# Kernel tuning notes

Hardware: AMD Instinct MI355X
Metric: run time of the kernel (lower is better)

## Reference

```python
"""Hybrid decoder layer (Hymba-style parallel head groups) over all positions at once.

Each layer:
  u = RMSNorm(h)
  one combined input projection of u -> columns partitioned into
    mLSTM group (4 heads): q, k (short causal conv + SiLU), v, output gate o, input gate i, forget gate f
    dilated sliding-window attention group (8 heads): q, k, v (QK-norm + rotary)
  mLSTM: chunkwise-parallel matrix memory with exponential input gate, sigmoid forget gate, max stabiliser
  attention: every head evaluates the three causal dilated patterns (128,1),(512,4),(2048,16);
             the three outputs are combined per position weighted by their softmax denominators
  concat(mLSTM heads, attention heads) -> one output projection -> residual
  u2 = RMSNorm(h); SwiGLU FFN -> residual

Inputs: x (BATCH, SEQ, D_MODEL) float32 plus per-layer parameters stacked over DEPTH.
Output: (BATCH, SEQ, D_MODEL).
"""
import jax
import jax.numpy as jnp
from jax import lax
import numpy as np

D_MODEL = 2048
BATCH = 2
SEQ = 4096
DEPTH = 1

M_HEADS = 4
A_HEADS = 8
M_V_DIM = D_MODEL // 2 // M_HEADS
M_QK_DIM = M_V_DIM // 2
A_HEAD_DIM = D_MODEL // 2 // A_HEADS
M_CHUNK = 64
CONV_WIDTH = 4
GATE_CAP = 15.0
ATTN_PATTERNS = ((128, 1), (512, 4), (2048, 16))
ROPE_THETA = 10000.0
NORM_EPS = 1e-6
D_FF = ((8 * D_MODEL + 3 * 256 - 1) // (3 * 256)) * 256
M_QK_WIDTH = M_HEADS * M_QK_DIM
M_V_WIDTH = M_HEADS * M_V_DIM
A_WIDTH = A_HEADS * A_HEAD_DIM
MIX_WIDTH = M_V_WIDTH + A_WIDTH
SPLIT_SIZES = (M_QK_WIDTH, M_QK_WIDTH, M_V_WIDTH, M_V_WIDTH, M_HEADS, M_HEADS, A_WIDTH, A_WIDTH, A_WIDTH)
IN_WIDTH = 2 * M_QK_WIDTH + 2 * M_V_WIDTH + 2 * M_HEADS + 3 * A_WIDTH


def rms_norm(x, w):
    xf = x.astype(jnp.float32)
    y = xf * lax.rsqrt(jnp.mean(xf * xf, axis=-1, keepdims=True) + NORM_EPS)
    return y * w.astype(jnp.float32)


def to_heads(t, n_heads):
    b, s, _ = t.shape
    return t.reshape(b, s, n_heads, -1).transpose(0, 2, 1, 3)


def from_heads(t):
    b, h, s, d = t.shape
    return t.transpose(0, 2, 1, 3).reshape(b, s, h * d)


def soft_cap(z):
    return GATE_CAP * jnp.tanh(z / GATE_CAP)


def causal_short_conv(x, w, b):
    k_width = w.shape[0]
    s = x.shape[1]
    xp = jnp.pad(x, ((0, 0), (k_width - 1, 0), (0, 0)))
    y = b
    for j in range(k_width):
        y = y + w[j] * xp[:, j:j + s]
    return y


def rope_tables(s, dim):
    inv_freq = ROPE_THETA ** (-jnp.arange(0, dim, 2, dtype=jnp.float32) / dim)
    ang = jnp.arange(s, dtype=jnp.float32)[:, None] * inv_freq[None, :]
    return jnp.cos(ang), jnp.sin(ang)


def apply_rope(x, cos, sin):
    half = x.shape[-1] // 2
    x1, x2 = x[..., :half], x[..., half:]
    return jnp.concatenate([x1 * cos - x2 * sin, x2 * cos + x1 * sin], axis=-1)


def mlstm_chunkwise(q, k, v, i_pre, f_pre):
    """q,k (B,H,S,Dk), v (B,H,S,Dv), i_pre/f_pre (B,H,S) -> h (B,H,S,Dv), all float32."""
    b, h, s, dk = q.shape
    dv = v.shape[-1]
    L = M_CHUNK
    nc = s // L
    q = q.reshape(b, h, nc, L, dk) * (dk ** -0.5)
    k = k.reshape(b, h, nc, L, dk)
    v = v.reshape(b, h, nc, L, dv)
    log_i = i_pre.reshape(b, h, nc, L)
    log_f = jax.nn.log_sigmoid(f_pre).reshape(b, h, nc, L)
    cum_f = jnp.cumsum(log_f, axis=-1)
    g = cum_f[..., -1]
    a = g[..., None] - cum_f + log_i
    m_loc = jnp.max(a, axis=-1)
    w_state = jnp.exp(a - m_loc[..., None])
    kv_c = jnp.einsum('bhcl,bhcld,bhcle->bhcde', w_state, k, v)
    n_c = jnp.einsum('bhcl,bhcld->bhcd', w_state, k)

    def step(carry, inp):
        c_st, n_st, m_st = carry
        kv, nn, ml, gg = inp
        m_new = jnp.maximum(gg + m_st, ml)
        s_old = jnp.exp(gg + m_st - m_new)
        s_new = jnp.exp(ml - m_new)
        c_new = s_old[..., None, None] * c_st + s_new[..., None, None] * kv
        n_new = s_old[..., None] * n_st + s_new[..., None] * nn
        return (c_new, n_new, m_new), (c_st, n_st, m_st)

    init = (jnp.zeros((b, h, dk, dv), jnp.float32), jnp.zeros((b, h, dk), jnp.float32),
            jnp.zeros((b, h), jnp.float32))
    xs = (jnp.moveaxis(kv_c, 2, 0), jnp.moveaxis(n_c, 2, 0), jnp.moveaxis(m_loc, 2, 0), jnp.moveaxis(g, 2, 0))
    _, (c_prev, n_prev, m_prev) = lax.scan(step, init, xs)
    c_prev = jnp.moveaxis(c_prev, 0, 2)
    n_prev = jnp.moveaxis(n_prev, 0, 2)
    m_prev = jnp.moveaxis(m_prev, 0, 2)

    causal = jnp.tril(jnp.ones((L, L), dtype=bool))
    d_log = cum_f[..., :, None] - cum_f[..., None, :] + log_i[..., None, :]
    d_log = jnp.where(causal, d_log, -jnp.inf)
    inter_log = cum_f + m_prev[..., None]
    m_t = jnp.maximum(inter_log, jnp.max(d_log, axis=-1))
    p_intra = jnp.exp(d_log - m_t[..., None])
    w_inter = jnp.exp(inter_log - m_t)
    s_qk = jnp.einsum('bhctd,bhcsd->bhcts', q, k) * p_intra
    num = (w_inter[..., None] * jnp.einsum('bhctd,bhcde->bhcte', q, c_prev)
           + jnp.einsum('bhcts,bhcse->bhcte', s_qk, v))
    den = w_inter * jnp.einsum('bhctd,bhcd->bhct', q, n_prev) + jnp.sum(s_qk, axis=-1)
    out = num / jnp.maximum(jnp.abs(den), jnp.exp(-m_t))[..., None]
    return out.reshape(b, h, s, dv)


def dilated_window_attention(q, k, v, window, dilation):
    """Causal: query t attends to t, t-d, ..., t-window. q,k,v (B,H,S,Dh) float32.
    Returns output (B,H,S,Dh) and log softmax denominator (B,H,S)."""
    b, h, s, dh = q.shape
    w_sub = window // dilation
    L = s // dilation
    nb = -(-L // w_sub)
    lp = nb * w_sub

    def to_sub(t):
        t = t.reshape(b, h, L, dilation, dh).transpose(0, 1, 3, 2, 4)
        return jnp.pad(t, ((0, 0), (0, 0), (0, 0), (0, lp - L), (0, 0)))

    def band(t):
        t = jnp.pad(t, ((0, 0), (0, 0), (0, 0), (w_sub, 0), (0, 0))).reshape(b, h, dilation, nb + 1, w_sub, dh)
        return jnp.concatenate([t[:, :, :, :-1], t[:, :, :, 1:]], axis=4)

    qb = to_sub(q).reshape(b, h, dilation, nb, w_sub, dh)
    kb = band(to_sub(k))
    vb = band(to_sub(v))
    scores = jnp.einsum('bhrnqd,bhrnkd->bhrnqk', qb, kb) * (dh ** -0.5)
    qi = jnp.arange(w_sub)[:, None]
    kj = jnp.arange(2 * w_sub)[None, :]
    blk = jnp.arange(nb)[:, None, None]
    dist = qi + w_sub - kj
    valid = (dist >= 0) & (dist <= w_sub) & (blk * w_sub + kj - w_sub >= 0)
    scores = jnp.where(valid, scores, -jnp.inf)
    m = jnp.max(scores, axis=-1, keepdims=True)
    p = jnp.exp(scores - m)
    den = jnp.sum(p, axis=-1)
    o = jnp.einsum('bhrnqk,bhrnkd->bhrnqd', p, vb) / den[..., None]
    lse = m[..., 0] + jnp.log(den)
    o = o.reshape(b, h, dilation, lp, dh)[:, :, :, :L].transpose(0, 1, 3, 2, 4).reshape(b, h, s, dh)
    lse = lse.reshape(b, h, dilation, lp)[:, :, :, :L].transpose(0, 1, 3, 2).reshape(b, h, s)
    return o, lse


def setup_inputs(seed: int = 0) -> dict:
    key = jax.random.key(seed)
    ks = jax.random.split(key, 20)
    f32 = jnp.float32

    def nrm(k, shape, scale):
        return jax.random.normal(k, shape, f32) * scale

    return {
        "x": nrm(ks[0], (BATCH, SEQ, D_MODEL), 1.0),
        "norm1_w": 1.0 + nrm(ks[1], (DEPTH, D_MODEL), 0.02),
        "w_in": nrm(ks[2], (DEPTH, D_MODEL, IN_WIDTH), D_MODEL ** -0.5),
        "conv_w": nrm(ks[3], (DEPTH, CONV_WIDTH, 2 * M_QK_WIDTH), CONV_WIDTH ** -0.5),
        "conv_b": nrm(ks[4], (DEPTH, 2 * M_QK_WIDTH), 0.01),
        "igate_b": nrm(ks[5], (DEPTH, M_HEADS), 0.1),
        "fgate_b": jnp.linspace(3.0, 6.0, M_HEADS, dtype=f32) + nrm(ks[6], (DEPTH, M_HEADS), 0.1),
        "q_norm_w": 1.0 + nrm(ks[7], (DEPTH, A_HEAD_DIM), 0.02),
        "k_norm_w": 1.0 + nrm(ks[8], (DEPTH, A_HEAD_DIM), 0.02),
        "mlstm_norm_w": 1.0 + nrm(ks[9], (DEPTH, M_HEADS, M_V_DIM), 0.02),
        "attn_norm_w": 1.0 + nrm(ks[10], (DEPTH, A_HEADS, A_HEAD_DIM), 0.02),
        "w_out": nrm(ks[11], (DEPTH, MIX_WIDTH, D_MODEL), MIX_WIDTH ** -0.5),
        "norm2_w": 1.0 + nrm(ks[12], (DEPTH, D_MODEL), 0.02),
        "w_gate": nrm(ks[13], (DEPTH, D_MODEL, D_FF), D_MODEL ** -0.5),
        "w_up": nrm(ks[14], (DEPTH, D_MODEL, D_FF), D_MODEL ** -0.5),
        "w_down": nrm(ks[15], (DEPTH, D_FF, D_MODEL), D_FF ** -0.5),
    }


def reference(x, norm1_w, w_in, conv_w, conv_b, igate_b, fgate_b, q_norm_w, k_norm_w,
              mlstm_norm_w, attn_norm_w, w_out, norm2_w, w_gate, w_up, w_down):
    dtype = x.dtype
    s = x.shape[1]
    cos, sin = rope_tables(s, A_HEAD_DIM)
    split_points = np.cumsum(SPLIT_SIZES)[:-1].tolist()
    h = x
    for l in range(DEPTH):
        u = rms_norm(h, norm1_w[l]).astype(dtype)
        proj = jnp.matmul(u, w_in[l]).astype(jnp.float32)
        mq, mk, mv, mo, mi, mf, aq, ak, av = jnp.split(proj, split_points, axis=-1)

        qk = jax.nn.silu(causal_short_conv(jnp.concatenate([mq, mk], axis=-1),
                                           conv_w[l].astype(jnp.float32), conv_b[l].astype(jnp.float32)))
        mq, mk = qk[..., :M_QK_WIDTH], qk[..., M_QK_WIDTH:]
        i_pre = soft_cap(mi + igate_b[l].astype(jnp.float32)).transpose(0, 2, 1)
        f_pre = soft_cap(mf + fgate_b[l].astype(jnp.float32)).transpose(0, 2, 1)
        hm = mlstm_chunkwise(to_heads(mq, M_HEADS), to_heads(mk, M_HEADS), to_heads(mv, M_HEADS), i_pre, f_pre)
        hm = rms_norm(hm, mlstm_norm_w[l][:, None, :])
        hm = from_heads(hm) * jax.nn.sigmoid(mo)

        qa = apply_rope(rms_norm(to_heads(aq, A_HEADS), q_norm_w[l]), cos, sin)
        ka = apply_rope(rms_norm(to_heads(ak, A_HEADS), k_norm_w[l]), cos, sin)
        va = to_heads(av, A_HEADS)
        outs = []
        lses = []
        for window, dilation in ATTN_PATTERNS:
            o_p, lse_p = dilated_window_attention(qa, ka, va, window, dilation)
            outs.append(o_p)
            lses.append(lse_p)
        alpha = jax.nn.softmax(jnp.stack(lses, axis=0), axis=0)
        ha = jnp.einsum('pbhs,pbhsd->bhsd', alpha, jnp.stack(outs, axis=0))
        ha = from_heads(rms_norm(ha, attn_norm_w[l][:, None, :]))

        mix = jnp.concatenate([hm, ha], axis=-1).astype(dtype)
        h = h + jnp.matmul(mix, w_out[l])

        u2 = rms_norm(h, norm2_w[l]).astype(dtype)
        ff = jax.nn.silu(jnp.matmul(u2, w_gate[l])) * jnp.matmul(u2, w_up[l])
        h = h + jnp.matmul(ff, w_down[l])
    return h.astype(dtype)
```

## Files before the change

### kernel.hip

```cpp
#include <hip/hip_runtime.h>
#include <cstdio>
#include <cstdint>

#define LAS __attribute__((address_space(3)))
#define GAS __attribute__((address_space(1)))
typedef unsigned short bf16;
typedef short bf16x8 __attribute__((ext_vector_type(8)));
typedef short s16x4 __attribute__((ext_vector_type(4)));
typedef float f32x4 __attribute__((ext_vector_type(4)));
typedef float f32x2 __attribute__((ext_vector_type(2)));
typedef unsigned u32x4 __attribute__((ext_vector_type(4)));
typedef unsigned u32x2 __attribute__((ext_vector_type(2)));
typedef __bf16 bf16x2_t __attribute__((ext_vector_type(2)));

constexpr int BATCH = 2, SEQ = 4096, DM = 2048, MTOK = BATCH * SEQ;
constexpr int INW = 6152, NPROJ = 6144, DFF = 5632, NGU = 2 * DFF;
constexpr int PC_MQ = 0, PC_MK = 512, PC_MO = 1024, PC_MV = 2048, PC_AQ = 3072, PC_AK = 4096, PC_AV = 5120;
constexpr float NORM_EPS = 1e-6f;
constexpr int NWAVES = 8;

constexpr size_t MiB = 1u << 20;
constexpr size_t WS_CTL = 0, CTL_ZERO_BYTES = 32 * 1024;
constexpr size_t WS_GLI = 1 * MiB;
constexpr size_t WS_GLF = WS_GLI + 128 * 1024;
constexpr size_t WS_SUMSQ = WS_GLF + 128 * 1024;
constexpr size_t WS_MSC = WS_SUMSQ + 32 * 1024;
constexpr size_t WS_NC = WS_MSC + 8 * 1024;
constexpr size_t WS_COS = 2 * MiB, WS_SIN = 3 * MiB;
constexpr size_t WS_WIN = 6 * MiB;
constexpr size_t WS_KV = 6 * MiB;
constexpr size_t WS_U = 30 * MiB;
constexpr size_t WS_PROJ = 62 * MiB;
constexpr size_t WS_WOUT = 158 * MiB;
constexpr size_t WS_WGU = 166 * MiB;
constexpr size_t WS_WDN = 210 * MiB;
constexpr size_t WS_OP0 = 38 * MiB;
constexpr size_t WS_OP1 = 232 * MiB;
constexpr size_t WS_PL0 = 248 * MiB, WS_PL1 = WS_PL0 + 256 * 1024;
constexpr size_t WS_END = 249 * MiB;
constexpr int CW_BAR = 4096;

constexpr int RING_BYTES = 131072;
constexpr int MISC_OFF = 147456 - 256;
constexpr int LDS_BYTES = 147456;

__device__ __forceinline__ unsigned cvtpk(float lo, float hi) { f32x2 v = {lo, hi}; bf16x2_t b = __builtin_convertvector(v, bf16x2_t); return __builtin_bit_cast(unsigned, b); }
__device__ __forceinline__ float bf_lo(unsigned w) { return __uint_as_float(w << 16); }
__device__ __forceinline__ float bf_hi(unsigned w) { return __uint_as_float(w & 0xffff0000u); }
__device__ __forceinline__ void unpack8(u32x4 w, float* f) { f[0] = bf_lo(w.x); f[1] = bf_hi(w.x); f[2] = bf_lo(w.y); f[3] = bf_hi(w.y); f[4] = bf_lo(w.z); f[5] = bf_hi(w.z); f[6] = bf_lo(w.w); f[7] = bf_hi(w.w); }
__device__ __forceinline__ u32x4 pack8(const float* f) { u32x4 w; w.x = cvtpk(f[0], f[1]); w.y = cvtpk(f[2], f[3]); w.z = cvtpk(f[4], f[5]); w.w = cvtpk(f[6], f[7]); return w; }
#define DPP_MOV_F(v, ctrl) __uint_as_float((unsigned)__builtin_amdgcn_mov_dpp((int)__float_as_uint(v), (ctrl), 0xf, 0xf, true))
__device__ __forceinline__ float row16_sum(float v) { v += DPP_MOV_F(v, 0xB1); v += DPP_MOV_F(v, 0x4E); v += DPP_MOV_F(v, 0x124); v += DPP_MOV_F(v, 0x128); return v; }
__device__ __forceinline__ float x16_sum(float v) { const auto r = __builtin_amdgcn_permlane16_swap(__float_as_uint(v), __float_as_uint(v), false, false); return __uint_as_float(r[0]) + __uint_as_float(r[1]); }
__device__ __forceinline__ float x32_sum(float v) { const auto r = __builtin_amdgcn_permlane32_swap(__float_as_uint(v), __float_as_uint(v), false, false); return __uint_as_float(r[0]) + __uint_as_float(r[1]); }
__device__ __forceinline__ float x16_max(float v) { const auto r = __builtin_amdgcn_permlane16_swap(__float_as_uint(v), __float_as_uint(v), false, false); return fmaxf(__uint_as_float(r[0]), __uint_as_float(r[1])); }
__device__ __forceinline__ float x32_max(float v) { const auto r = __builtin_amdgcn_permlane32_swap(__float_as_uint(v), __float_as_uint(v), false, false); return fmaxf(__uint_as_float(r[0]), __uint_as_float(r[1])); }
__device__ __forceinline__ float xg_sum(float v) { return x32_sum(x16_sum(v)); }
__device__ __forceinline__ float xg_max(float v) { return x32_max(x16_max(v)); }
__device__ __forceinline__ float wave_sum(float v) { return xg_sum(row16_sum(v)); }
__device__ __forceinline__ float wave_max(float v) {
#pragma unroll
    for (int o = 1; o < 64; o <<= 1) v = fmaxf(v, __shfl_xor(v, o));
    return v;
}
__device__ __forceinline__ s16x4 vtr(const LAS unsigned char* p) { return __builtin_bit_cast(s16x4, __builtin_amdgcn_ds_read_tr16_b64_v4i16((LAS s16x4*)p)); }
__device__ __forceinline__ bf16x8 cat4(s16x4 a, s16x4 b) { return (bf16x8){a[0], a[1], a[2], a[3], b[0], b[1], b[2], b[3]}; }
#define LDS_WAIT() asm volatile("s_waitcnt lgkmcnt(0)" ::: "memory")
#define VM_WAIT() asm volatile("s_waitcnt vmcnt(0)" ::: "memory")
#define SBAR() __builtin_amdgcn_sched_barrier(0)
#define MFMA16(a, b, c) __builtin_amdgcn_mfma_f32_16x16x32_bf16((a), (b), (c), 0, 0, 0)

namespace pg8 {
constexpr int BM = 256, BK = 64, HALF = 128, HTB = HALF * BK * 2, STAGE_BYTES = 8 * HTB, NXCD = 8, WGM = 8;
__host__ __device__ __forceinline__ int lds_byte(int r, int c) { const int st = (r >> 4) * 2 + (c >> 5), rr = r & 15, cc = c & 31, ob = rr * 64 + cc * 2; return st * 1024 + (ob ^ (((ob >> 9) & 1) << 5)); }
__host__ __device__ __forceinline__ void stage_rc(int b, int& R, int& C) { const int st = b / 1024, sb = b % 1024, swz = sb ^ (((sb >> 9) & 1) << 5); R = (st >> 1) * 16 + swz / 64; C = (st & 1) * 32 + (swz % 64) / 2; }
__host__ __device__ __forceinline__ int perm32(int rho) { const int n = rho >> 4, i = rho & 15; return 8 * (i >> 2) + 4 * n + (i & 3); }
struct Unit { int pm, pn, ord; };
struct Gemm { const bf16* A; const bf16* Bt; int M, N, K, lda; };
struct StaticOrder {
    int nM, nN, nwg, G, c;
    __device__ void init(int M, int N, int G_, int c_) { nM = M / BM; nN = N / BM; nwg = nM * nN; G = G_; c = c_; }
    __device__ bool next(int i, Unit& u) const {
        const long L = (long)i * G + c; if (L >= nwg) return false; u.ord = i;
        int wgid = (int)L; { const int q = nwg / NXCD, r = nwg % NXCD, xcd = wgid % NXCD, off = wgid / NXCD; wgid = (xcd < r ? xcd * (q + 1) : r * (q + 1) + (xcd - r) * q) + off; }
        const int nig = WGM * nN, gid = wgid / nig, fm = gid * WGM, gsz = (nM - fm) < WGM ? (nM - fm) : WGM;
        u.pm = fm + ((wgid % nig) % gsz); u.pn = (wgid % nig) / gsz; return true;
    }
};
struct EpiBf16 {
    static constexpr bool PERM = true, HAS_INIT = false;
    bf16* O; int ldc;
    __device__ __forceinline__ void operator()(const f32x4 (&acc)[2][2][4][2], const Unit& u, int wr, int wc, int fr, int fq) const {
        const int row0 = u.pm * BM + wr * 64 + fr, col0 = u.pn * BM + wc * 32 + 8 * fq;
#pragma unroll
        for (int ai = 0; ai < 2; ++ai)
#pragma unroll
            for (int m = 0; m < 4; ++m) { bf16* rowp = O + (size_t)(row0 + ai * HALF + m * 16) * ldc + col0;
#pragma unroll
                for (int bj = 0; bj < 2; ++bj) { const f32x4 v0 = acc[ai][bj][m][0], v1 = acc[ai][bj][m][1];
                    u32x4 w; w.x = cvtpk(v0[0], v0[1]); w.y = cvtpk(v0[2], v0[3]); w.z = cvtpk(v1[0], v1[1]); w.w = cvtpk(v1[2], v1[3]);
                    *(u32x4*)(rowp + bj * HALF) = w; } }
    }
};
struct EpiRes1 {
    static constexpr bool PERM = false, HAS_INIT = true;
    const float* xres; float* out; bf16* h1b; float* sumsq; int ldc; bool dry;
    __device__ __forceinline__ void init(f32x4 (&acc)[2][2][4][2], const Unit& u, int wr, int wc, int fr, int fq) const {
        const int col0 = u.pn * BM + wc * 32 + 4 * fq;
#pragma unroll
        for (int ai = 0; ai < 2; ++ai)
#pragma unroll
            for (int m = 0; m < 4; ++m) { const size_t off = (size_t)(u.pm * BM + ai * HALF + wr * 64 + m * 16 + fr) * ldc + col0;
#pragma unroll
                for (int bj = 0; bj < 2; ++bj)
#pragma unroll
                    for (int n = 0; n < 2; ++n) acc[ai][bj][m][n] = __builtin_nontemporal_load((const f32x4*)(xres + off + bj * HALF + n * 16)); }
    }
    __device__ __forceinline__ void operator()(const f32x4 (&acc)[2][2][4][2], const Unit& u, int wr, int wc, int fr, int fq) const {
        const int col0 = u.pn * BM + wc * 32 + 4 * fq;
#pragma unroll
        for (int ai = 0; ai < 2; ++ai)
#pragma unroll
            for (int m = 0; m < 4; ++m) { const int row = u.pm * BM + ai * HALF + wr * 64 + m * 16 + fr; const size_t off = (size_t)row * ldc + col0; float ss = 0.f;
#pragma unroll
                for (int bj = 0; bj < 2; ++bj)
#pragma unroll
                    for (int n = 0; n < 2; ++n) { const size_t o2 = off + bj * HALF + n * 16; const f32x4 h = acc[ai][bj][m][n];
                        u32x2 w; w.x = cvtpk(h[0], h[1]); w.y = cvtpk(h[2], h[3]); if (!dry) { *(u32x2*)(h1b + o2) = w; }
                        ss += (h[0] * h[0] + h[1] * h[1]) + (h[2] * h[2] + h[3] * h[3]); }
                ss = xg_sum(ss);
                if (fq == 0 && !dry) atomicAdd(sumsq + row, ss); }
    }
};
struct EpiSwiGLU {
    static constexpr bool PERM = true, HAS_INIT = false;
    bf16* O; int ldc; const LAS float* rsl; const float* sumsq;
    __device__ __forceinline__ void operator()(const f32x4 (&acc)[2][2][4][2], const Unit& u, int wr, int wc, int fr, int fq) const {
        const int col0 = u.pn * HALF + wc * 32 + 8 * fq;
#pragma unroll
        for (int ai = 0; ai < 2; ++ai)
#pragma unroll
            for (int m = 0; m < 4; ++m) { const int rl = ai * HALF + wr * 64 + m * 16 + fr; const int row = u.pm * BM + rl;
                const float rs = (u.ord < 8) ? rsl[u.ord * 256 + rl] : __builtin_amdgcn_rsqf(sumsq[row] * (1.0f / DM) + NORM_EPS);
                float f[8];
#pragma unroll
                for (int n = 0; n < 2; ++n)
#pragma unroll
                    for (int j = 0; j < 4; ++j) { const float g = acc[ai][0][m][n][j] * rs, up = acc[ai][1][m][n][j] * rs; f[n * 4 + j] = g * __builtin_amdgcn_rcpf(1.0f + __expf(-g)) * up; }
                *(u32x4*)(O + (size_t)row * ldc + col0) = pack8(f); }
    }
};
struct EpiRes2 {
    static constexpr bool PERM = false, HAS_INIT = true;
    const bf16* h1b; float* out; int ldc; bool dry;
    __device__ __forceinline__ void init(f32x4 (&acc)[2][2][4][2], const Unit& u, int wr, int wc, int fr, int fq) const {
        const int col0 = u.pn * BM + wc * 32 + 4 * fq;
#pragma unroll
        for (int ai = 0; ai < 2; ++ai)
#pragma unroll
            for (int m = 0; m < 4; ++m) { const size_t off = (size_t)(u.pm * BM + ai * HALF + wr * 64 + m * 16 + fr) * ldc + col0;
#pragma unroll
                for (int bj = 0; bj < 2; ++bj)
#pragma unroll
                    for (int n = 0; n < 2; ++n) { const u32x2 w = __builtin_nontemporal_load((const u32x2*)(h1b + off + bj * HALF + n * 16)); acc[ai][bj][m][n] = (f32x4){bf_lo(w.x), bf_hi(w.x), bf_lo(w.y), bf_hi(w.y)}; } }
    }
    __device__ __forceinline__ void operator()(const f32x4 (&acc)[2][2][4][2], const Unit& u, int wr, int wc, int fr, int fq) const {
        const int col0 = u.pn * BM + wc * 32 + 4 * fq;
#pragma unroll
        for (int ai = 0; ai < 2; ++ai)
#pragma unroll
            for (int m = 0; m < 4; ++m) { const size_t off = (size_t)(u.pm * BM + ai * HALF + wr * 64 + m * 16 + fr) * ldc + col0;
#pragma unroll
                for (int bj = 0; bj < 2; ++bj)
#pragma unroll
                    for (int n = 0; n < 2; ++n) { if (!dry) __builtin_nontemporal_store(acc[ai][bj][m][n], (f32x4*)(out + off + bj * HALF + n * 16)); } }
    }
};

template <class Epi, bool ALIGN_EPI>
__device__ __forceinline__ void gemm_phase(LAS unsigned char* lds, const Gemm g, const StaticOrder& S, const Epi& E) {
    int tid = threadIdx.x; asm volatile("" : "+v"(tid));
    const int wid = __builtin_amdgcn_readfirstlane(tid >> 6), lane = tid & 63, wr = wid >> 2, wc = wid & 3, fr = lane & 15, fq = lane >> 4;
    const int K = g.K, nt = K / BK;
    unsigned voffA[2], voffB[2];
#pragma unroll
    for (int i = 0; i < 2; ++i) { int R, C; stage_rc(tid * 16 + i * 8192, R, C); const int Rb = Epi::PERM ? ((R & ~31) + perm32(R & 31)) : R;
        voffA[i] = (unsigned)(R * g.lda + C) * 2u; voffB[i] = (unsigned)(Rb * K + C) * 2u; }
    const size_t kstep = (size_t)(BK * 2);
    const size_t hstepA = (size_t)HALF * g.lda * 2, hstepB = (size_t)HALF * K * 2;
    const size_t tstepA = 2 * hstepA, tstepB = 2 * hstepB;
    const unsigned ldsw = (unsigned)wid * 1024u;
    const int aoff = lds_byte(wr * 64 + fr, fq * 8), boff = lds_byte(wc * 32 + fr, fq * 8);
#define PG8_SA(b, h) (((b) * 2 + (h)) * HTB)
#define PG8_SB(b, h) ((4 + (b) * 2 + (h)) * HTB)
#define PG8_STAGE(bufoff, gbase, voff) do { _Pragma("unroll") for (int _i = 0; _i < 2; ++_i) \
        __builtin_amdgcn_global_load_lds((const unsigned*)((const char*)(gbase) + (voff)[_i]), (LAS unsigned*)(lds + (bufoff) + ldsw + _i * 8192), 16, 0, 0); } while (0)
#define PG8_LDA(dst, b, h) do { _Pragma("unroll") for (int m = 0; m < 4; ++m) _Pragma("unroll") for (int k = 0; k < 2; ++k) dst[m][k] = *(const LAS bf16x8*)(lds + PG8_SA(b, h) + aoff + m * 2048 + k * 1024); } while (0)
#define PG8_LDB(dst, b, h) do { _Pragma("unroll") for (int n = 0; n < 2; ++n) _Pragma("unroll") for (int k = 0; k < 2; ++k) dst[n][k] = *(const LAS bf16x8*)(lds + PG8_SB(b, h) + boff + n * 2048 + k * 1024); } while (0)
#define PG8_MMA(ai, bj, At, Bt) do { __builtin_amdgcn_s_setprio(1); _Pragma("unroll") for (int m = 0; m < 4; ++m) _Pragma("unroll") for (int n = 0; n < 2; ++n) _Pragma("unroll") for (int k = 0; k < 2; ++k) \
        acc[ai][bj][m][n] = __builtin_amdgcn_mfma_f32_16x16x32_bf16(Bt[n][k], At[m][k], acc[ai][bj][m][n], 0, 0, 0); __builtin_amdgcn_s_setprio(0); } while (0)
#define PG8_WAIT_V(n) asm volatile("s_waitcnt vmcnt(" #n ")" ::: "memory")
#define PG8_WAIT_L(n) asm volatile("s_waitcnt lgkmcnt(" #n ")" ::: "memory")
#define PG8_BAR __builtin_amdgcn_s_barrier()
#define PG8_SCHED __builtin_amdgcn_sched_barrier(0)
    Unit cur, nxt; int ui = 0;
    if (!S.next(0, cur)) return;
    f32x4 acc[2][2][4][2];
    if constexpr (Epi::HAS_INIT) { E.init(acc, cur, wr, wc, fr, fq); }
    else {
#pragma unroll
    for (int a = 0; a < 2; ++a)
#pragma unroll
        for (int b = 0; b < 2; ++b)
#pragma unroll
            for (int m = 0; m < 4; ++m)
#pragma unroll
                for (int n = 0; n < 2; ++n) acc[a][b][m][n] = (f32x4){0.f, 0.f, 0.f, 0.f};
    }
    bf16x8 At[4][2], B0[2][2], B1[2][2];
    const char* cA = (const char*)g.A + (size_t)cur.pm * tstepA; const char* cB = (const char*)g.Bt + (size_t)cur.pn * tstepB;
    PG8_STAGE(PG8_SB(0, 0), cB, voffB); PG8_STAGE(PG8_SB(0, 1), cB + hstepB, voffB); PG8_STAGE(PG8_SA(0, 0), cA, voffA); PG8_STAGE(PG8_SA(0, 1), cA + hstepA, voffA);
    if (wr == 1) PG8_BAR;
    PG8_WAIT_V(2); PG8_BAR;
    PG8_STAGE(PG8_SB(1, 0), cB + kstep, voffB); PG8_STAGE(PG8_SA(1, 0), cA + kstep, voffA); PG8_STAGE(PG8_SB(1, 1), cB + hstepB + kstep, voffB);
    PG8_WAIT_V(6); PG8_BAR;
    for (;;) {
        const bool has_next = S.next(ui + 1, nxt);
        const char* nA = has_next ? (const char*)g.A + (size_t)nxt.pm * tstepA : cA; const char* nB = has_next ? (const char*)g.Bt + (size_t)nxt.pn * tstepB : cB;
        for (int t = 0; t < nt; t += 2) {
            const bool last = (t == nt - 2);
            const char* a1 = cA + (size_t)(t + 1) * kstep;
            const char* a2 = last ? nA : cA + (size_t)(t + 2) * kstep; const char* b2 = last ? nB : cB + (size_t)(t + 2) * kstep;
            const char* a3 = a2 + kstep; const char* b3 = b2 + kstep;
            PG8_LDB(B0, 0, 0); PG8_LDB(B1, 0, 1); PG8_SCHED; PG8_LDA(At, 0, 0); PG8_STAGE(PG8_SA(1, 1), a1 + hstepA, voffA);
            PG8_WAIT_V(8); PG8_WAIT_L(0); PG8_BAR; PG8_MMA(0, 0, At, B0); PG8_MMA(0, 1, At, B1); PG8_BAR; PG8_SCHED;
            PG8_LDA(At, 0, 1); PG8_STAGE(PG8_SB(0, 0), b2, voffB); PG8_STAGE(PG8_SB(0, 1), b2 + hstepB, voffB); PG8_STAGE(PG8_SA(0, 0), a2, voffA);
            PG8_WAIT_V(8); PG8_WAIT_L(0); PG8_BAR; PG8_MMA(1, 0, At, B0); PG8_MMA(1, 1, At, B1); PG8_BAR; PG8_SCHED;
            PG8_LDB(B0, 1, 0); PG8_LDB(B1, 1, 1); PG8_SCHED; PG8_LDA(At, 1, 0); PG8_STAGE(PG8_SA(0, 1), a2 + hstepA, voffA);
            PG8_WAIT_V(8); PG8_WAIT_L(0); PG8_BAR; PG8_MMA(0, 0, At, B0); PG8_MMA(0, 1, At, B1); PG8_BAR; PG8_SCHED;
            PG8_LDA(At, 1, 1); PG8_STAGE(PG8_SB(1, 0), b3, voffB); PG8_STAGE(PG8_SB(1, 1), b3 + hstepB, voffB); PG8_STAGE(PG8_SA(1, 0), a3, voffA);
            PG8_WAIT_V(8); PG8_WAIT_L(0); PG8_BAR; PG8_MMA(1, 0, At, B0); PG8_MMA(1, 1, At, B1); PG8_BAR; PG8_SCHED;
        }
        if constexpr (ALIGN_EPI) { if (wr == 0) PG8_BAR; }
        E(acc, cur, wr, wc, fr, fq);
        if (!has_next) break;
        if constexpr (Epi::HAS_INIT) { E.init(acc, nxt, wr, wc, fr, fq); }
        else {
#pragma unroll
        for (int a = 0; a < 2; ++a)
#pragma unroll
            for (int b = 0; b < 2; ++b)
#pragma unroll
                for (int m = 0; m < 4; ++m)
#pragma unroll
                    for (int n = 0; n < 2; ++n) acc[a][b][m][n] = (f32x4){0.f, 0.f, 0.f, 0.f};
        }
        cur = nxt; cA = nA; cB = nB; ++ui;
        if constexpr (ALIGN_EPI) { if (wr == 1) PG8_BAR; }
    }
    PG8_WAIT_V(0);
    if constexpr (!ALIGN_EPI) { if (wr == 0) PG8_BAR; }
    PG8_BAR;
#undef PG8_SA
#undef PG8_SB
#undef PG8_STAGE
#undef PG8_LDA
#undef PG8_LDB
#undef PG8_MMA
#undef PG8_WAIT_V
#undef PG8_WAIT_L
#undef PG8_BAR
#undef PG8_SCHED
}
}

#define XB_TMO      128
#define XB_XCNT(j)  (256  + 64 * (j))
#define XB_XSUB(j)  (1280 + 64 * (j))
#define XB_XGEN(j)  (2304 + 64 * (j))
#define XB_TOP      3328
#define XB_TOPGEN   3392
#define XCD_BAR_WORDS 3456
#define XB_SPIN_CAP (1u << 18)
__device__ __forceinline__ unsigned xb_ld(unsigned* p)              { return __hip_atomic_load(p, __ATOMIC_RELAXED, __HIP_MEMORY_SCOPE_AGENT); }
__device__ __forceinline__ unsigned xb_add(unsigned* p, unsigned v) { return __hip_atomic_fetch_add(p, v, __ATOMIC_RELAXED, __HIP_MEMORY_SCOPE_AGENT); }
__device__ __forceinline__ unsigned xb_xcc_id() { return (unsigned)__builtin_amdgcn_s_getreg((3 << 11) | 20) & 0xFu; }
#define XB_SPIN(cond, bar) do { unsigned _sp = 0; while (cond) { __builtin_amdgcn_s_sleep(1); \
    if ((++_sp & 255u) == 0u) { if (xb_ld(&(bar)[XB_TMO])) break; if (_sp > XB_SPIN_CAP) { atomicAdd(&(bar)[XB_TMO], 1u); break; } } } } while (0)
struct XcdBarrier { unsigned* bar; unsigned x; volatile LAS unsigned* st; };
__device__ __forceinline__ XcdBarrier xcd_barrier_post(unsigned* bar, volatile LAS unsigned* st) {
    XcdBarrier b; b.bar = bar; b.x = xb_xcc_id(); b.st = st;
    if (threadIdx.x == 0) (void)xb_add(&bar[XB_XCNT(b.x)], 1u);
    return b;
}
__device__ __forceinline__ void xcd_barrier_complete(unsigned* bar, unsigned x, unsigned& nloc, unsigned& nx) {
    const unsigned G = gridDim.x * gridDim.y * gridDim.z;
    unsigned sum, cnt, mine, sp = 0u;
    for (;;) {
        sum = 0u; cnt = 0u; mine = 0u;
#pragma unroll
        for (unsigned j = 0; j < 16; ++j) { const unsigned c = xb_ld(&bar[XB_XCNT(j)]); sum += c; cnt += (c > 0u) ? 1u : 0u; mine = (j == x) ? c : mine; }
        if (sum == G) break;
        __builtin_amdgcn_s_sleep(1);
        if ((++sp & 255u) == 0u) { if (xb_ld(&bar[XB_TMO])) break; if (sp > XB_SPIN_CAP) { atomicAdd(&bar[XB_TMO], 1u); break; } }
    }
    nloc = mine > 0u ? mine : 1u; nx = cnt > 0u ? cnt : 1u;
}
__device__ __forceinline__ void xcd_barrier(const XcdBarrier& b) {
    asm volatile("s_waitcnt vmcnt(0)" ::: "memory");
    __syncthreads();
    if (threadIdx.x == 0) {
        unsigned* bar = b.bar;
        __builtin_amdgcn_s_waitcnt(0);
        unsigned nloc = b.st[0], nx = b.st[1];
        if (nloc == 0u) { xcd_barrier_complete(bar, b.x, nloc, nx); b.st[0] = nloc; b.st[1] = nx; }
        const unsigned old = xb_add(&bar[XB_XSUB(b.x)], 1u);
        const unsigned gen = old / nloc;
        if (old + 1u == (gen + 1u) * nloc) {
            __builtin_amdgcn_fence(__ATOMIC_RELEASE, "agent");
            asm volatile("s_waitcnt vmcnt(0)" ::: "memory");
            const unsigned og = xb_add(&bar[XB_TOP], 1u);
            const unsigned tg = og / nx;
            if (og + 1u == (tg + 1u) * nx) xb_add(&bar[XB_TOPGEN], 1u);
            else XB_SPIN(xb_ld(&bar[XB_TOPGEN]) == tg, bar);
            __builtin_amdgcn_fence(__ATOMIC_ACQUIRE, "agent");
            xb_add(&bar[XB_XGEN(b.x)], 1u);
            asm volatile("s_waitcnt vmcnt(0)" ::: "memory");
        } else {
            XB_SPIN(xb_ld(&bar[XB_XGEN(b.x)]) == gen, bar);
            __builtin_amdgcn_fence(__ATOMIC_ACQUIRE, "agent");
            asm volatile("s_waitcnt vmcnt(0)" ::: "memory");
        }
    }
    __syncthreads();
}

struct Args {
    const float* x; const float* norm1_w; const float* w_in; const float* conv_w; const float* conv_b; const float* igate_b; const float* fgate_b;
    const float* q_norm_w; const float* k_norm_w; const float* mlstm_norm_w; const float* attn_norm_w; const float* w_out; const float* norm2_w;
    const float* w_gate; const float* w_up; const float* w_down;
    float* out; unsigned char* ws; int dry; int pad;
};

struct TItem { const float* W; bf16* WT; const float* kscale; int ldw, K, nsrc0, ndst0, k0, kperm; };
__device__ __forceinline__ void titem_load(const TItem& t, f32x4 (&v)[8], float (&ks)[8], const float* ksafe, int lane) {
    const float* src = t.W + (size_t)t.k0 * t.ldw + t.nsrc0 + (lane & 7) * 4;
    const float* kp = (t.kscale ? t.kscale : ksafe) + t.k0 + (lane >> 3);
#pragma unroll
    for (int i = 0; i < 8; ++i) { const int kk = 8 * i + (lane >> 3); const int kr = t.kperm ? (32 * (kk >> 5) + 16 * ((kk >> 2) & 1) + 4 * ((kk >> 3) & 3) + (kk & 3)) : kk;
        v[i] = __builtin_nontemporal_load((const f32x4*)(src + (size_t)kr * t.ldw)); ks[i] = kp[8 * i]; }
}
__device__ __forceinline__ void titem_finish(const TItem& t, const f32x4 (&v)[8], const float (&ks)[8], LAS float* scr, int lane) {
#pragma unroll
    for (int i = 0; i < 8; ++i) { const int kk = 8 * i + (lane >> 3); const float sc = t.kscale ? ks[i] : 1.0f; LAS float* d = scr + kk * 33 + (lane & 7) * 4;
        d[0] = v[i][0] * sc; d[1] = v[i][1] * sc; d[2] = v[i][2] * sc; d[3] = v[i][3] * sc; }
    LDS_WAIT(); asm volatile("" ::: "memory");
    const int c = lane & 7;
#pragma unroll
    for (int j = 0; j < 4; ++j) { const int n = (lane >> 3) + 8 * j; const LAS float* s = scr + (8 * c) * 33 + n;
        u32x4 o; o.x = cvtpk(s[0 * 33], s[1 * 33]); o.y = cvtpk(s[2 * 33], s[3 * 33]); o.z = cvtpk(s[4 * 33], s[5 * 33]); o.w = cvtpk(s[6 * 33], s[7 * 33]);
        *(u32x4*)(t.WT + (size_t)(t.ndst0 + n) * t.K + t.k0 + 8 * c) = o; }
    LDS_WAIT(); asm volatile("" ::: "memory");
}
__device__ __forceinline__ int win_src_col(int nd) {
    if (nd < 1024) return nd;
    if (nd < 2048) return nd + 1024;
    if (nd < 3072) return nd - 1024;
    return nd + 8;
}


__device__ __forceinline__ float scan_add64(float v, int lane) {
#pragma unroll
    for (int o = 1; o < 64; o <<= 1) { const float t = __shfl_up(v, o); if (lane >= o) v += t; }
    return v;
}
__device__ __forceinline__ float scan_max64(float v, int lane) {
#pragma unroll
    for (int o = 1; o < 64; o <<= 1) { const float t = __shfl_up(v, o); if (lane >= o) v = fmaxf(v, t); }
    return v;
}
__device__ __forceinline__ void conv_issue(const bf16* proj, int b, int c, int col0, int tid, u32x4 (&raw)[2][4]) {
    const int rr = tid >> 4, cc = (tid & 15) * 8;
#pragma unroll
    for (int half = 0; half < 2; ++half)
#pragma unroll
        for (int j = 0; j < 4; ++j) { const int tt = c * 64 + rr + 32 * half - 3 + j; const int ttc = tt < 0 ? 0 : tt;
            raw[half][j] = *(const u32x4*)(proj + (size_t)(b * SEQ + ttc) * NPROJ + col0 + cc); }
}
template <bool ROWW>
__device__ __forceinline__ void conv_finish(const u32x4 (&raw)[2][4], const float* conv_w, const float* conv_b, int c, int ch0, float rscale, float wlane, LAS unsigned char* tile, int tid) {
    const int rr = tid >> 4, cc = (tid & 15) * 8;
    float w[4][8], bb[8];
#pragma unroll
    for (int j = 0; j < 4; ++j) { const f32x4 w0 = *(const f32x4*)(conv_w + j * 1024 + ch0 + cc), w1 = *(const f32x4*)(conv_w + j * 1024 + ch0 + cc + 4);
        w[j][0] = w0[0]; w[j][1] = w0[1]; w[j][2] = w0[2]; w[j][3] = w0[3]; w[j][4] = w1[0]; w[j][5] = w1[1]; w[j][6] = w1[2]; w[j][7] = w1[3]; }
    { const f32x4 b0 = *(const f32x4*)(conv_b + ch0 + cc), b1 = *(const f32x4*)(conv_b + ch0 + cc + 4);
      bb[0] = b0[0]; bb[1] = b0[1]; bb[2] = b0[2]; bb[3] = b0[3]; bb[4] = b1[0]; bb[5] = b1[1]; bb[6] = b1[2]; bb[7] = b1[3]; }
#pragma unroll
    for (int half = 0; half < 2; ++half) {
        const int l = rr + 32 * half, t = c * 64 + l;
        float y[8];
#pragma unroll
        for (int e = 0; e < 8; ++e) y[e] = bb[e];
#pragma unroll
        for (int j = 0; j < 4; ++j) { const bool inb = (t - 3 + j) >= 0; u32x4 rz = raw[half][j];
            rz.x = inb ? rz.x : 0u; rz.y = inb ? rz.y : 0u; rz.z = inb ? rz.z : 0u; rz.w = inb ? rz.w : 0u;
            float x[8]; unpack8(rz, x);
#pragma unroll
            for (int e = 0; e < 8; ++e) y[e] += w[j][e] * x[e]; }
        float sc = rscale;
        if (ROWW) sc *= __shfl(wlane, l);
#pragma unroll
        for (int e = 0; e < 8; ++e) y[e] = y[e] * __builtin_amdgcn_rcpf(1.0f + __expf(-y[e])) * sc;
        *(LAS u32x4*)(tile + l * 288 + cc * 2) = pack8(y);
    }
}
__device__ __forceinline__ void v_issue(const bf16* proj, int b, int c, int h, int tid, u32x4 (&vv)[4]) {
#pragma unroll
    for (int p = 0; p < 4; ++p) { const int row = p * 16 + (tid >> 5), ch = tid & 31;
        vv[p] = *(const u32x4*)(proj + (size_t)(b * SEQ + c * 64 + row) * NPROJ + PC_MV + h * 256 + ch * 8); }
}
__device__ __forceinline__ void v_store(const u32x4 (&vv)[4], LAS unsigned char* tile, int tid) {
#pragma unroll
    for (int p = 0; p < 4; ++p) { const int row = p * 16 + (tid >> 5), ch = tid & 31;
        *(LAS u32x4*)(tile + row * 544 + ch * 16) = vv[p]; }
}

__device__ __forceinline__ void q_prep(const bf16* qrow, const float* rcos, const float* rsin, const float* qnw, int tq, int g, bf16x8 (&qf)[4]) {
    float q[4][8]; float ss = 0.f;
#pragma unroll
    for (int ks = 0; ks < 4; ++ks) { const u32x4 raw = *(const u32x4*)(qrow + 32 * ks + 8 * g); unpack8(raw, q[ks]);
#pragma unroll
        for (int e = 0; e < 8; ++e) ss += q[ks][e] * q[ks][e]; }
    ss = xg_sum(ss);
    const float rq = __builtin_amdgcn_rsqf(ss * (1.0f / 128.0f) + NORM_EPS);
#pragma unroll
    for (int ks = 0; ks < 2; ++ks) {
        const int c0 = 32 * ks + 8 * g;
#pragma unroll
        for (int e4 = 0; e4 < 2; ++e4) {
            const f32x4 cs = *(const f32x4*)(rcos + tq * 64 + c0 + 4 * e4), sn = *(const f32x4*)(rsin + tq * 64 + c0 + 4 * e4);
            const f32x4 w1 = *(const f32x4*)(qnw + c0 + 4 * e4), w2 = *(const f32x4*)(qnw + 64 + c0 + 4 * e4);
#pragma unroll
            for (int e = 0; e < 4; ++e) { const float y1 = q[ks][4 * e4 + e] * rq * w1[e], y2 = q[ks + 2][4 * e4 + e] * rq * w2[e];
                q[ks][4 * e4 + e] = y1 * cs[e] - y2 * sn[e]; q[ks + 2][4 * e4 + e] = y2 * cs[e] + y1 * sn[e]; }
        }
    }
#pragma unroll
    for (int ks = 0; ks < 4; ++ks) { const u32x4 w = pack8(q[ks]); qf[ks] = __builtin_bit_cast(bf16x8, w); }
}
struct AUnit { int b, h, d, r, n; bf16* po0; float* pl0; };
template <bool FINAL>
__device__ __forceinline__ void attn_pair(bf16* proj, const float* rcos, const float* rsin, const float* qnw, float mref, const float* anw, const AUnit& ua, const AUnit& ub,
                                          LAS unsigned char* lds_all, bf16* po1, float* pl1, int tid_in, bool dry) {
    int tid = tid_in; asm volatile("" : "+v"(tid));
    const int lane = tid & 63, wave = __builtin_amdgcn_readfirstlane(tid >> 6);
    const int team = wave >> 2, w4 = wave & 3;
    const int b = team ? ub.b : ua.b, h = team ? ub.h : ua.h, d = team ? ub.d : ua.d, r = team ? ub.r : ua.r, n = team ? ub.n : ua.n;
    bf16* po0 = team ? ub.po0 : ua.po0; float* pl0 = team ? ub.pl0 : ua.pl0;
    LAS unsigned char* lds = lds_all + team * 36864;
    const int j = lane & 15, g = lane >> 4, qp = j >> 2, p = lane & 3;
    const int tt = tid & 255, srow = tt >> 4, sch = tt & 15;
    const bf16* kcol = proj + (size_t)b * SEQ * NPROJ + PC_AK + h * 128 + sch * 8;
    const bf16* vcol = kcol + (PC_AV - PC_AK);
    const int kt0 = (n == 0) ? 4 : 0;
    const int sub0 = 128 * (n - 1) + srow;
    u32x4 rk[2][2], rv[2][2];
#define AT_ISSUE(set, t) do { const int tc_ = ((t) < 8) ? (t) : 7; _Pragma("unroll") for (int hh_ = 0; hh_ < 2; ++hh_) { const size_t tok_ = (size_t)((sub0 + 32 * tc_ + 16 * hh_) * d + r); \
        rk[set][hh_] = *(const u32x4*)(kcol + tok_ * NPROJ); rv[set][hh_] = *(const u32x4*)(vcol + tok_ * NPROJ); } } while (0)
#define AT_WRITE(set, t) do { LAS unsigned char* Kn_ = lds + ((t) & 1) * 18432; _Pragma("unroll") for (int hh_ = 0; hh_ < 2; ++hh_) { \
        *(LAS u32x4*)(Kn_ + (srow + 16 * hh_) * 288 + sch * 16) = rk[set][hh_]; *(LAS u32x4*)(Kn_ + 9216 + (srow + 16 * hh_) * 288 + sch * 16) = rv[set][hh_]; } } while (0)
#define WG_BAR() do { asm volatile("s_waitcnt lgkmcnt(0)" ::: "memory"); __builtin_amdgcn_s_barrier(); asm volatile("" ::: "memory"); } while (0)
    AT_ISSUE(0, kt0); AT_ISSUE(1, kt0 + 1);
    bf16x8 qf[2][4]; int qi[2]; int tq[2];
    const int G0 = w4, G1 = 7 - w4;
    qi[0] = 16 * G0 + j; qi[1] = 16 * G1 + j; tq[0] = (128 * n + qi[0]) * d + r; tq[1] = (128 * n + qi[1]) * d + r;
    const int lo0 = G0 >> 1, lo1 = G1 >> 1;
#pragma unroll
    for (int gi = 0; gi < 2; ++gi) { const bf16* qrow = proj + (size_t)(b * SEQ + tq[gi]) * NPROJ + PC_AQ + h * 128 + 8 * g;
#pragma unroll
        for (int ks = 0; ks < 4; ++ks) qf[gi][ks] = *(const bf16x8*)(qrow + 32 * ks); }
    AT_WRITE(0, kt0);
    for (int kb_ = 0; kb_ < kt0; ++kb_) WG_BAR();
    WG_BAR();
    float l_run[2] = {0.f, 0.f};
    f32x4 o[2][8];
    if (FINAL) {
#pragma unroll
        for (int gi = 0; gi < 2; ++gi) { const size_t trow = (size_t)(b * SEQ + tq[gi]);
            const float l0 = pl0[trow * 8 + h], l1 = pl1[trow * 8 + h];
            const float a0 = __builtin_amdgcn_exp2f(l0 - mref), a1 = __builtin_amdgcn_exp2f(l1 - mref);
            l_run[gi] = (g == 0) ? a0 + a1 : 0.f;
            const bf16* p0 = po0 + trow * 1024 + h * 128 + g * 8; const bf16* p1 = po1 + trow * 1024 + h * 128 + g * 8;
#pragma unroll
            for (int np = 0; np < 4; ++np) { const u32x4 x0 = *(const u32x4*)(p0 + 32 * np), x1 = *(const u32x4*)(p1 + 32 * np); float f0[8], f1[8]; unpack8(x0, f0); unpack8(x1, f1);
#pragma unroll
                for (int e = 0; e < 4; ++e) { o[gi][2 * np][e] = a0 * f0[e] + a1 * f1[e]; o[gi][2 * np + 1][e] = a0 * f0[4 + e] + a1 * f1[4 + e]; } }
        }
    } else {
#pragma unroll
        for (int gi = 0; gi < 2; ++gi)
#pragma unroll
            for (int nf = 0; nf < 8; ++nf) o[gi][nf] = (f32x4){0.f, 0.f, 0.f, 0.f};
    }
    const float SC = 0.08838834764831845f * 1.4426950408889634f;
    const float nmref = -mref;
#define AT_SM(gi, kt, s0, s1) do { \
                float x[8]; float ps = 0.f; \
                _Pragma("unroll") for (int e = 0; e < 8; ++e) { const int kj = 32 * (kt) + 16 * (e >> 2) + 4 * g + (e & 3); const float sv = (e < 4) ? s0[e & 3] : s1[e & 3]; \
                    const bool valid = (kj >= qi[gi]) && (kj <= qi[gi] + 128); \
                    const float pe = __builtin_amdgcn_exp2f(__builtin_fmaf(sv, SC, nmref)); \
                    x[e] = valid ? pe : 0.f; ps += x[e]; } \
                l_run[gi] += ps; \
                const u32x4 pw = pack8(x); pb[gi] = __builtin_bit_cast(bf16x8, pw); } while (0)
#define AT_ONE(gi, kt) do { \
            f32x4 sA = {0.f, 0.f, 0.f, 0.f}, sB = {0.f, 0.f, 0.f, 0.f}; \
            _Pragma("unroll") for (int ks = 0; ks < 4; ++ks) { \
                const bf16x8 k0 = *(const LAS bf16x8*)(Kt + j * 288 + (32 * ks + 8 * g) * 2), k1 = *(const LAS bf16x8*)(Kt + (16 + j) * 288 + (32 * ks + 8 * g) * 2); \
                sA = MFMA16(k0, qf[gi][ks], sA); sB = MFMA16(k1, qf[gi][ks], sB); } \
            bf16x8 pb[2]; AT_SM(gi, kt, sA, sB); \
            _Pragma("unroll") for (int nf = 0; nf < 8; ++nf) { \
                const s16x4 a0 = vtr(Vt + (4 * g + qp) * 288 + (16 * nf + 4 * p) * 2), a1 = vtr(Vt + (16 + 4 * g + qp) * 288 + (16 * nf + 4 * p) * 2); \
                o[gi][nf] = MFMA16(cat4(a0, a1), pb[gi], o[gi][nf]); } } while (0)
#define AT_STEP(kt, setn, setw) do { \
        LAS unsigned char* Kt = lds + ((kt) & 1) * 18432; LAS unsigned char* Vt = Kt + 9216; \
        AT_ISSUE(setn, (kt) + 2); \
        const bool act0 = (kt) >= lo0 && (kt) <= lo0 + 4, act1 = (kt) >= lo1 && (kt) <= lo1 + 4; \
        if (act0 && act1) { \
            f32x4 sA[2], sB[2]; sA[0] = (f32x4){0.f, 0.f, 0.f, 0.f}; sA[1] = sA[0]; sB[0] = sA[0]; sB[1] = sA[0]; \
            _Pragma("unroll") for (int ks = 0; ks < 4; ++ks) { \
                const bf16x8 k0 = *(const LAS bf16x8*)(Kt + j * 288 + (32 * ks + 8 * g) * 2), k1 = *(const LAS bf16x8*)(Kt + (16 + j) * 288 + (32 * ks + 8 * g) * 2); \
                sA[0] = MFMA16(k0, qf[0][ks], sA[0]); sB[0] = MFMA16(k1, qf[0][ks], sB[0]); sA[1] = MFMA16(k0, qf[1][ks], sA[1]); sB[1] = MFMA16(k1, qf[1][ks], sB[1]); } \
            bf16x8 pb[2]; \
            AT_SM(0, kt, sA[0], sB[0]); AT_SM(1, kt, sA[1], sB[1]); \
            _Pragma("unroll") for (int nf = 0; nf < 8; ++nf) { \
                const s16x4 a0 = vtr(Vt + (4 * g + qp) * 288 + (16 * nf + 4 * p) * 2), a1 = vtr(Vt + (16 + 4 * g + qp) * 288 + (16 * nf + 4 * p) * 2); \
                const bf16x8 vf = cat4(a0, a1); \
                o[0][nf] = MFMA16(vf, pb[0], o[0][nf]); o[1][nf] = MFMA16(vf, pb[1], o[1][nf]); } \
        } else if (act0) { AT_ONE(0, kt); } else if (act1) { AT_ONE(1, kt); } \
        if ((kt) + 1 < 8) AT_WRITE(setw, (kt) + 1); \
        WG_BAR(); } while (0)
#pragma unroll 1
    for (int kt = kt0; kt < 8; kt += 2) { AT_STEP(kt, 0, 1); AT_STEP(kt + 1, 1, 0); }
#undef AT_STEP
#undef AT_ONE
#undef AT_SM
#undef AT_ISSUE
#undef AT_WRITE
    f32x4 anwv[8];
    if (FINAL) {
#pragma unroll
        for (int nf = 0; nf < 8; ++nf) anwv[nf] = *(const f32x4*)(anw + h * 128 + 16 * nf + 4 * g);
    }
#pragma unroll
    for (int gi = 0; gi < 2; ++gi) {
        float lr = l_run[gi]; lr = xg_sum(lr);
        const float inv = __builtin_amdgcn_rcpf(lr);
        const float lse2 = mref + __log2f(lr);
        const size_t trow = (size_t)(b * SEQ + tq[gi]);
        if (!FINAL) {
            bf16* pp = po0 + trow * 1024 + h * 128 + g * 8;
#pragma unroll
            for (int np = 0; np < 4; ++np) { const f32x4 va = o[gi][2 * np] * inv, vb = o[gi][2 * np + 1] * inv; u32x4 ww; ww.x = cvtpk(va[0], va[1]); ww.y = cvtpk(va[2], va[3]); ww.z = cvtpk(vb[0], vb[1]); ww.w = cvtpk(vb[2], vb[3]);
                if (!dry) *(u32x4*)(pp + 32 * np) = ww; }
            if (g == 0 && !dry) pl0[trow * 8 + h] = lse2;
        } else {
            bf16* qrow = proj + trow * NPROJ + PC_AQ + h * 128;
            float ss = 0.f;
#pragma unroll
            for (int nf = 0; nf < 8; ++nf) { const f32x4 v = o[gi][nf] * inv; o[gi][nf] = v; ss += (v[0] * v[0] + v[1] * v[1]) + (v[2] * v[2] + v[3] * v[3]); }
            ss = xg_sum(ss);
            const float rn = __builtin_amdgcn_rsqf(ss * (1.0f / 128.0f) + NORM_EPS);
#pragma unroll
            for (int np = 0; np < 4; ++np) { const f32x4 va = o[gi][2 * np] * rn * anwv[2 * np], vb = o[gi][2 * np + 1] * rn * anwv[2 * np + 1];
                u32x4 ww; ww.x = cvtpk(va[0], va[1]); ww.y = cvtpk(va[2], va[3]); ww.z = cvtpk(vb[0], vb[1]); ww.w = cvtpk(vb[2], vb[3]); if (!dry) *(u32x4*)(qrow + 32 * np + 8 * g) = ww; }
        }
    }
}

#ifndef PROBE_PHASE
#define PROBE_PHASE -1
#endif
#define REP_BEGIN(k) for (int rep_ = (PROBE_PHASE == (k)) ? 0 : 1; rep_ < 2; ++rep_) { const bool dry = (rep_ == 0) && (a.dry != 0); (void)dry; \
    int tid = threadIdx.x; asm volatile("" : "+v"(tid)); const int lane = tid & 63, wave = __builtin_amdgcn_readfirstlane(tid >> 6); \
    const int gw = vcu * NWAVES + wave, gt = vcu * (NWAVES * 64) + tid; (void)lane; (void)wave; (void)gw; (void)gt;
#define REP_END }

__global__ void __launch_bounds__(NWAVES * 64, 2) hymba_fwd(Args a) {
    extern __shared__ __attribute__((aligned(16))) unsigned char lds_raw[];
    LAS unsigned char* lds = (LAS unsigned char*)lds_raw;
    volatile LAS unsigned* MISC = (volatile LAS unsigned*)(lds + MISC_OFF);
    const int tid = threadIdx.x, lane = tid & 63, wave = __builtin_amdgcn_readfirstlane(tid >> 6);
    const int G = gridDim.x; const int bx = blockIdx.x; const int vcu = (G % 8 == 0) ? (bx % 8) * (G / 8) + bx / 8 : bx;
    unsigned char* ws = a.ws;
    unsigned* ctl = (unsigned*)(ws + WS_CTL);
    float* gli = (float*)(ws + WS_GLI); float* glf = (float*)(ws + WS_GLF); float* sumsq = (float*)(ws + WS_SUMSQ);
    float* msc_g = (float*)(ws + WS_MSC); float* msc_ml = msc_g + 512; float* msc_mp = msc_g + 1024;
    float* ncb = (float*)(ws + WS_NC);
    float* rcos = (float*)(ws + WS_COS); float* rsin = (float*)(ws + WS_SIN);
    bf16* WinT = (bf16*)(ws + WS_WIN); bf16* kvT = (bf16*)(ws + WS_KV); bf16* Ub = (bf16*)(ws + WS_U); bf16* H1b = (bf16*)(ws + WS_U);
    bf16* proj = (bf16*)(ws + WS_PROJ); bf16* FF = (bf16*)(ws + WS_PROJ);
    bf16* op0 = (bf16*)(ws + WS_OP0); bf16* op1 = (bf16*)(ws + WS_OP1); float* pl0 = (float*)(ws + WS_PL0); float* pl1 = (float*)(ws + WS_PL1);
    bf16* WoutT = (bf16*)(ws + WS_WOUT); bf16* WguT = (bf16*)(ws + WS_WGU); bf16* WdnT = (bf16*)(ws + WS_WDN);

    for (int u = tid; u < (LDS_BYTES - MISC_OFF) / 4; u += NWAVES * 64) ((LAS unsigned*)(lds + MISC_OFF))[u] = 0u;
    __syncthreads();
    XcdBarrier bar = xcd_barrier_post(ctl + CW_BAR, MISC + 8);
    const int NGW = G * NWAVES, NGT = G * NWAVES * 64;

    REP_BEGIN(0)
        for (int i = gt; i < MTOK; i += NGT) sumsq[i] = 0.f;
        for (int i = gt; i < SEQ * 64; i += NGT) {
            const int pos = i >> 6, fi = i & 63;
            const float invf = (float)exp2(-(double)fi * (13.287712379549449 / 64.0));
            const float ang = (float)pos * invf;
            const double rev = (double)ang * 0.15915494309189535; const double fr_ = rev - rint(rev);
            const float ar = (float)(fr_ * 6.283185307179586);
            rcos[i] = cosf(ar); rsin[i] = sinf(ar);
        }
        {
            LAS float* scr = (LAS float*)(lds + wave * 16384);
            constexpr int I_IN = (DM / 64) * (NPROJ / 32), I_OUT = (DM / 64) * (DM / 32), I_GU = (DM / 64) * (NGU / 32), I_DN = (DFF / 64) * (DM / 32);
            constexpr int NITEMS = I_IN + I_OUT + I_GU;
            auto decode = [&](int it) -> TItem {
                TItem t; int r = it;
                if (r < I_IN) { const int nblk = NPROJ / 32, kb = r / nblk, nb = r % nblk; t = TItem{a.w_in, WinT, nullptr, INW, DM, win_src_col(nb * 32), nb * 32, kb * 64, 0}; return t; } r -= I_IN;
                if (r < I_OUT) { const int nblk = DM / 32, kb = r / nblk, nb = r % nblk; t = TItem{a.w_out, WoutT, nullptr, DM, DM, nb * 32, nb * 32, kb * 64, 1}; return t; } r -= I_OUT;
                { const int nblk = NGU / 32, kb = r / nblk, nb = r % nblk; const int nd = nb * 32, pn = nd >> 8, j = nd & 255;
                    t = TItem{(j < 128) ? a.w_gate : a.w_up, WguT, a.norm2_w, DFF, DM, pn * 128 + (j & 127), nd, kb * 64, 0}; return t; }
            };
            int it = gw;
            if (it < NITEMS) {
                TItem cur = decode(it); f32x4 vc[8]; float kc[8]; titem_load(cur, vc, kc, a.norm2_w, lane);
                for (;;) {
                    const int nx = it + NGW; const bool more = nx < NITEMS;
                    f32x4 vn[8]; float kn[8];
                    const TItem nt = decode(more ? nx : it); titem_load(nt, vn, kn, a.norm2_w, lane);
                    titem_finish(cur, vc, kc, scr, lane);
                    if (!more) break;
                    cur = nt; it = nx;
#pragma unroll
                    for (int i = 0; i < 8; ++i) { vc[i] = vn[i]; kc[i] = kn[i]; }
                }
            }
        }
        __syncthreads();
        LAS float* wg = (LAS float*)lds;
        for (int k = tid; k < DM; k += NWAVES * 64) { const f32x4 g0 = *(const f32x4*)(a.w_in + (size_t)k * INW + 3072), g1 = *(const f32x4*)(a.w_in + (size_t)k * INW + 3076);
            wg[0 * DM + k] = g0[0]; wg[1 * DM + k] = g0[1]; wg[2 * DM + k] = g0[2]; wg[3 * DM + k] = g0[3];
            wg[4 * DM + k] = g1[0]; wg[5 * DM + k] = g1[1]; wg[6 * DM + k] = g1[2]; wg[7 * DM + k] = g1[3]; }
        __syncthreads();
        f32x4 w1v[8];
#pragma unroll
        for (int j = 0; j < 8; ++j) w1v[j] = ((const f32x4*)a.norm1_w)[lane + 64 * j];
        for (int m = gw; m < MTOK; m += NGW) {
            const f32x4* xr = (const f32x4*)(a.x + (size_t)m * DM) + lane;
            f32x4 v[8]; float s = 0.f;
#pragma unroll
            for (int j = 0; j < 8; ++j) { v[j] = __builtin_nontemporal_load(xr + 64 * j); s += (v[j][0] * v[j][0] + v[j][1] * v[j][1]) + (v[j][2] * v[j][2] + v[j][3] * v[j][3]); }
            const float rstd = __builtin_amdgcn_rsqf(wave_sum(s) * (1.0f / DM) + NORM_EPS);
            u32x2* o8 = (u32x2*)(Ub + (size_t)m * DM) + lane;
#pragma unroll
            for (int j = 0; j < 8; ++j) { v[j] = v[j] * rstd * w1v[j]; u32x2 w; w.x = cvtpk(v[j][0], v[j][1]); w.y = cvtpk(v[j][2], v[j][3]); o8[64 * j] = w; }
            float z = 0.f;
#pragma unroll 1
            for (int gi = 0; gi < 8; ++gi) { float t = 0.f;
#pragma unroll
                for (int j = 0; j < 8; ++j) { const f32x4 w4 = *(const LAS f32x4*)(wg + gi * DM + 256 * j + 4 * lane); t += (v[j][0] * w4[0] + v[j][1] * w4[1]) + (v[j][2] * w4[2] + v[j][3] * w4[3]); }
                t = wave_sum(t); z = (lane == gi) ? t : z; }
            if (lane < 8) {
                const int hh = lane & 3;
                if (lane < 4) { gli[m * 4 + hh] = 15.0f * tanhf((z + a.igate_b[hh]) * (1.0f / 15.0f)); }
                else { const float fp = 15.0f * tanhf((z + a.fgate_b[hh]) * (1.0f / 15.0f)); glf[m * 4 + hh] = -log1pf(expf(-fp)); }
            }
        }
    REP_END
    xcd_barrier(bar);

    REP_BEGIN(1)
        pg8::Gemm g{Ub, WinT, MTOK, NPROJ, DM, DM}; pg8::StaticOrder S; S.init(MTOK, NPROJ, G, bx);
        pg8::EpiBf16 E{proj, NPROJ};
        pg8::gemm_phase<pg8::EpiBf16, true>(lds, g, S, E);
    REP_END
    xcd_barrier(bar);

    REP_BEGIN(2)
        {
            const int c0 = 4 * (tid & 15), rstride = NGT >> 4;
            for (int which = 0; which < 2; ++which) {
                const float* nw = which ? a.k_norm_w : a.q_norm_w; const int colb = which ? PC_AK : PC_AQ;
                const f32x4 w1 = *(const f32x4*)(nw + c0), w2 = *(const f32x4*)(nw + 64 + c0);
                for (int idx0 = gt >> 4; idx0 < MTOK * 8; idx0 += 4 * rstride) {
                    u32x2 r1[4], r2[4]; f32x4 cs[4], sn[4];
#pragma unroll
                    for (int q = 0; q < 4; ++q) { const int idx = idx0 + q * rstride;
                        if (idx < MTOK * 8) { const int m = idx >> 3, hh = idx & 7, pos = m & (SEQ - 1); const bf16* kp = proj + (size_t)m * NPROJ + colb + hh * 128;
                            r1[q] = *(const u32x2*)(kp + c0); r2[q] = *(const u32x2*)(kp + 64 + c0); cs[q] = *(const f32x4*)(rcos + pos * 64 + c0); sn[q] = *(const f32x4*)(rsin + pos * 64 + c0); } }
#pragma unroll
                    for (int q = 0; q < 4; ++q) { const int idx = idx0 + q * rstride;
                        if (idx < MTOK * 8) { const int m = idx >> 3, hh = idx & 7; bf16* kp = proj + (size_t)m * NPROJ + colb + hh * 128;
                            float x1[4] = {bf_lo(r1[q].x), bf_hi(r1[q].x), bf_lo(r1[q].y), bf_hi(r1[q].y)}, x2[4] = {bf_lo(r2[q].x), bf_hi(r2[q].x), bf_lo(r2[q].y), bf_hi(r2[q].y)};
                            float ss = 0.f;
#pragma unroll
                            for (int e = 0; e < 4; ++e) ss += x1[e] * x1[e] + x2[e] * x2[e];
                            ss = row16_sum(ss);
                            const float rk = __builtin_amdgcn_rsqf(ss * (1.0f / 128.0f) + NORM_EPS);
                            float o1[4], o2[4];
#pragma unroll
                            for (int e = 0; e < 4; ++e) { const float y1 = x1[e] * rk * w1[e], y2 = x2[e] * rk * w2[e]; o1[e] = y1 * cs[q][e] - y2 * sn[q][e]; o2[e] = y2 * cs[q][e] + y1 * sn[q][e]; }
                            u32x2 wv; wv.x = cvtpk(o1[0], o1[1]); wv.y = cvtpk(o1[2], o1[3]); if (!dry) *(u32x2*)(kp + c0) = wv;
                            wv.x = cvtpk(o2[0], o2[1]); wv.y = cvtpk(o2[2], o2[3]); if (!dry) *(u32x2*)(kp + 64 + c0) = wv; } }
                }
            }
        }
        LAS unsigned char* KW = lds; LAS unsigned char* VT = lds + 36864;
        const int g = lane >> 4, qp = (lane & 15) >> 2, p = lane & 3;
        for (int u = vcu; u < 256; u += G) {
            const int b = u >> 7, h = (u >> 5) & 3, c0 = 2 * (u & 31);
            const int tok = b * SEQ + c0 * 64 + lane;
            const float liA = gli[tok * 4 + h], lfA = glf[tok * 4 + h], liB = gli[(tok + 64) * 4 + h], lfB = glf[(tok + 64) * 4 + h];
            u32x4 rawA[2][4], rawB[2][4], vA[4], vB[4];
            conv_issue(proj, b, c0, PC_MK + h * 128, tid, rawA); v_issue(proj, b, c0, h, tid, vA);
            conv_issue(proj, b, c0 + 1, PC_MK + h * 128, tid, rawB); v_issue(proj, b, c0 + 1, h, tid, vB);
            const float cfA = scan_add64(lfA, lane), cfB = scan_add64(lfB, lane);
            const float gA = __shfl(cfA, 63), gB = __shfl(cfB, 63);
            const float avA = gA - cfA + liA + gB, avB = gB - cfB + liB;
            const float ml = wave_max(fmaxf(avA, avB));
            const float wA = __expf(avA - ml), wB = __expf(avB - ml);
            if (tid == 0) { msc_g[u] = gA + gB; msc_ml[u] = ml; }
            conv_finish<true>(rawA, a.conv_w, a.conv_b, c0, 512 + h * 128, 1.0f, wA, KW, tid); v_store(vA, VT, tid);
            conv_finish<true>(rawB, a.conv_w, a.conv_b, c0 + 1, 512 + h * 128, 1.0f, wB, KW + 64 * 288, tid); v_store(vB, VT + 64 * 544, tid);
            __syncthreads();
            f32x4 acc[8][2];
#pragma unroll
            for (int df = 0; df < 8; ++df) { acc[df][0] = (f32x4){0.f, 0.f, 0.f, 0.f}; acc[df][1] = (f32x4){0.f, 0.f, 0.f, 0.f}; }
#pragma unroll
            for (int kk = 0; kk < 4; ++kk) {
                bf16x8 bfr[2];
#pragma unroll
                for (int ef = 0; ef < 2; ++ef) { const int col = 32 * wave + 16 * ef + 4 * p;
                    bfr[ef] = cat4(vtr(VT + (32 * kk + 4 * g + qp) * 544 + col * 2), vtr(VT + (32 * kk + 16 + 4 * g + qp) * 544 + col * 2)); }
#pragma unroll
                for (int df = 0; df < 8; ++df) { const int col = 16 * df + 4 * p;
                    const bf16x8 af = cat4(vtr(KW + (32 * kk + 4 * g + qp) * 288 + col * 2), vtr(KW + (32 * kk + 16 + 4 * g + qp) * 288 + col * 2));
                    acc[df][0] = MFMA16(af, bfr[0], acc[df][0]); acc[df][1] = MFMA16(af, bfr[1], acc[df][1]); }
            }
#pragma unroll
            for (int ef = 0; ef < 2; ++ef) { const int e = 32 * wave + 16 * ef + (lane & 15);
#pragma unroll
                for (int df = 0; df < 8; ++df) { const f32x4 v = acc[df][ef]; u32x2 w; w.x = cvtpk(v[0], v[1]); w.y = cvtpk(v[2], v[3]);
                    *(u32x2*)(kvT + ((size_t)u * 256 + e) * 128 + 16 * df + 4 * g) = w; } }
            if (tid < 128) { float nsum = 0.f;
#pragma unroll 8
                for (int l = 0; l < 128; ++l) nsum += __uint_as_float((unsigned)(*(const LAS unsigned short*)(KW + l * 288 + tid * 2)) << 16);
                ncb[u * 128 + tid] = nsum; }
            __syncthreads();
        }
    REP_END
    xcd_barrier(bar);

    REP_BEGIN(3)
        LAS float* sg = (LAS float*)lds; LAS float* sml = sg + 256;
        for (int i = tid; i < 256; i += NWAVES * 64) { sg[i] = msc_g[i]; sml[i] = msc_ml[i]; }
        __syncthreads();
        for (int id = gt; id < 8 * 16384; id += NGT) {
            const int bh = id >> 14, pi = id & 16383;
            unsigned* base = (unsigned*)kvT + (size_t)bh * 32 * 16384 + pi;
            float c0 = 0.f, c1 = 0.f, m = 0.f;
            unsigned xv[32];
#pragma unroll
            for (int i = 0; i < 32; ++i) xv[i] = base[(size_t)i * 16384];
#pragma unroll
            for (int i = 0; i < 32; ++i) {
                const float gg = sg[bh * 32 + i], ml = sml[bh * 32 + i];
                const float mn = fmaxf(gg + m, ml), so = __expf(gg + m - mn), sn = __expf(ml - mn);
                if (!dry) base[(size_t)i * 16384] = cvtpk(c0, c1);
                c0 = so * c0 + sn * bf_lo(xv[i]); c1 = so * c1 + sn * bf_hi(xv[i]); m = mn;
            }
        }
        for (int id = gt; id < 8 * 128; id += NGT) {
            const int bh = id >> 7, dd = id & 127; float n = 0.f, m = 0.f;
            float* nb_ = ncb + (size_t)bh * 32 * 128 + dd;
            float xv[32];
#pragma unroll
            for (int i = 0; i < 32; ++i) xv[i] = nb_[i * 128];
#pragma unroll
            for (int i = 0; i < 32; ++i) {
                const float gg = sg[bh * 32 + i], ml = sml[bh * 32 + i];
                const float mn = fmaxf(gg + m, ml), so = __expf(gg + m - mn), sn = __expf(ml - mn);
                if (!dry) nb_[i * 128] = n;
                if (dd == 0) msc_mp[bh * 32 + i] = m;
                n = so * n + sn * xv[i]; m = mn;
            }
        }
        __syncthreads();
    REP_END
    REP_BEGIN(4)
        float mref;
        { const float bq = wave_max(fmaxf(fabsf(a.q_norm_w[lane]), fabsf(a.q_norm_w[64 + lane]))), bk = wave_max(fmaxf(fabsf(a.k_norm_w[lane]), fabsf(a.k_norm_w[64 + lane])));
          mref = fminf(128.0f * 1.02f * 0.08838834764831845f * 1.4426950408889634f * bq * bk, 60.0f); }
        for (int pidx = vcu; pidx < 512; pidx += G) {
            AUnit ua, ub;
            { const int u = pidx; ua = AUnit{u >> 8, (u >> 5) & 7, 4, (u >> 3) & 3, u & 7, op0, pl0}; }
            { const int v = pidx; const int bb = v >> 8; ub = AUnit{bb, (v >> 5) & 7, 16, (v >> 1) & 15, (v ^ bb) & 1, op1, pl1}; }
            attn_pair<false>(proj, rcos, rsin, a.q_norm_w, mref, a.attn_norm_w, ua, ub, lds, nullptr, nullptr, tid, dry);
        }
    REP_END
    xcd_barrier(bar);

    REP_BEGIN(5)
        float mref;
        { const float bq = wave_max(fmaxf(fabsf(a.q_norm_w[lane]), fabsf(a.q_norm_w[64 + lane]))), bk = wave_max(fmaxf(fabsf(a.k_norm_w[lane]), fabsf(a.k_norm_w[64 + lane])));
          mref = fminf(128.0f * 1.02f * 0.08838834764831845f * 1.4426950408889634f * bq * bk, 60.0f); }
        LAS unsigned char* QT = lds; LAS unsigned char* KT = lds + 18432; LAS unsigned char* VT = lds + 36864;
        LAS float* NP = (LAS float*)(lds + 71680); LAS float* XCH = (LAS float*)(lds + 72192); LAS unsigned char* CP = lds + 72704;
        LAS float* WL = (LAS float*)(lds + 146432);
        const int j = lane & 15, g = lane >> 4, qp = j >> 2, p = lane & 3;
        const int tf = wave & 3, eh = wave >> 2;
        for (int u = vcu; u < 256; u += G) {
            const int b = u >> 7, h = (u >> 5) & 3;
            float mprev = msc_mp[u];
            const bf16* csrc = kvT + (size_t)u * 256 * 128 + (size_t)(tid >> 4) * 128 + (tid & 15) * 8;
#pragma unroll
            for (int hh = 0; hh < 2; ++hh) {
                const int c = 2 * (u & 31) + hh;
                const int tok = b * SEQ + c * 64 + lane;
                const float li = gli[tok * 4 + h], lf = glf[tok * 4 + h];
                u32x4 rawq[2][4], rawk[2][4], vv[4], cv[8];
                conv_issue(proj, b, c, PC_MQ + h * 128, tid, rawq);
                conv_issue(proj, b, c, PC_MK + h * 128, tid, rawk);
                v_issue(proj, b, c, h, tid, vv);
                float npv = 0.f;
                if (hh == 0) { if (tid < 128) npv = ncb[u * 128 + tid]; }
                const float cf = scan_add64(lf, lane);
                const float bvec = li - cf;
                const float pm = scan_max64(bvec, lane);
                const float Mv = fmaxf(mprev, pm);
                const float wiv = __expf(mprev - Mv), emtv = __expf(-cf - Mv);
                float so_u = 0.f, m_u = 0.f;
                if (hh == 0) {
                    const float gsum = __shfl(cf, 63);
                    const float av = gsum + bvec;
                    const float mlA = wave_max(av);
                    m_u = fmaxf(gsum + mprev, mlA);
                    so_u = __expf(gsum + mprev - m_u);
                    if (wave == 0) WL[lane] = __expf(av - mlA) * __expf(mlA - m_u);
                }
                conv_finish<false>(rawq, a.conv_w, a.conv_b, c, h * 128, 0.08838834764831845f, 0.f, QT, tid);
                if (hh == 0) {
#pragma unroll
                    for (int it = 0; it < 8; ++it) cv[it] = *(const u32x4*)(csrc + (size_t)it * 32 * 128);
                }
                conv_finish<false>(rawk, a.conv_w, a.conv_b, c, 512 + h * 128, 1.0f, 0.f, KT, tid);
                v_store(vv, VT, tid);
                if (hh == 0) {
#pragma unroll
                    for (int it = 0; it < 8; ++it) *(LAS u32x4*)(CP + (it * 32 + (tid >> 4)) * 288 + (tid & 15) * 16) = cv[it];
                    if (tid < 128) NP[tid] = npv;
                }
                const int t_ = 16 * (wave & 3) + j;
                const bf16* orow_ = proj + (size_t)(b * SEQ + c * 64 + t_) * NPROJ;
                u32x2 mo_pre[8];
#pragma unroll
                for (int ef = 0; ef < 8; ++ef) mo_pre[ef] = *(const u32x2*)(orow_ + PC_MO + h * 256 + 128 * eh + 16 * ef + 4 * g);
                __syncthreads();
                const int t = 16 * tf + j;
                const float M_t = __shfl(Mv, t), wi_t = __shfl(wiv, t), emt_t = __shfl(emtv, t);
                bf16x8 qf[4];
#pragma unroll
                for (int ks = 0; ks < 4; ++ks) qf[ks] = *(const LAS bf16x8*)(QT + t * 288 + (32 * ks + 8 * g) * 2);
                float sp[4][4]; float rowsum = 0.f;
#pragma unroll
                for (int sf = 0; sf < 4; ++sf) {
                    f32x4 sa = {0.f, 0.f, 0.f, 0.f};
#pragma unroll
                    for (int ks = 0; ks < 4; ++ks) { const bf16x8 kfr = *(const LAS bf16x8*)(KT + (16 * sf + j) * 288 + (32 * ks + 8 * g) * 2); sa = MFMA16(kfr, qf[ks], sa); }
#pragma unroll
                    for (int rg = 0; rg < 4; ++rg) { const int sidx = 16 * sf + 4 * g + rg; const float bs = __shfl(bvec, sidx);
                        const float pv = (sidx <= t) ? __expf(bs - M_t) : 0.f; sp[sf][rg] = sa[rg] * pv; rowsum += sp[sf][rg]; }
                }
                bf16x8 pb[2];
#pragma unroll
                for (int kk = 0; kk < 2; ++kk) { float tmp[8] = {sp[2 * kk][0], sp[2 * kk][1], sp[2 * kk][2], sp[2 * kk][3], sp[2 * kk + 1][0], sp[2 * kk + 1][1], sp[2 * kk + 1][2], sp[2 * kk + 1][3]};
                    const u32x4 w = pack8(tmp); pb[kk] = __builtin_bit_cast(bf16x8, w); }
                f32x4 ai[8], ae[8];
#pragma unroll
                for (int ef = 0; ef < 8; ++ef) { ai[ef] = (f32x4){0.f, 0.f, 0.f, 0.f}; ae[ef] = (f32x4){0.f, 0.f, 0.f, 0.f}; }
#pragma unroll
                for (int kk = 0; kk < 2; ++kk) {
#pragma unroll
                    for (int ef = 0; ef < 8; ++ef) { const int col = 128 * eh + 16 * ef + 4 * p;
                        const bf16x8 af = cat4(vtr(VT + (32 * kk + 4 * g + qp) * 544 + col * 2), vtr(VT + (32 * kk + 16 + 4 * g + qp) * 544 + col * 2));
                        ai[ef] = MFMA16(af, pb[kk], ai[ef]); }
                }
#pragma unroll
                for (int ef = 0; ef < 8; ++ef) {
#pragma unroll
                    for (int ks = 0; ks < 4; ++ks) { const bf16x8 cfr = *(const LAS bf16x8*)(CP + (128 * eh + 16 * ef + j) * 288 + (32 * ks + 8 * g) * 2); ae[ef] = MFMA16(cfr, qf[ks], ae[ef]); }
                }
                float qn = 0.f;
#pragma unroll
                for (int ks = 0; ks < 4; ++ks) { float qv[8]; unpack8(__builtin_bit_cast(u32x4, qf[ks]), qv);
#pragma unroll
                    for (int e = 0; e < 8; ++e) qn += qv[e] * NP[32 * ks + 8 * g + e]; }
                qn = xg_sum(qn);
                rowsum = xg_sum(rowsum);
                const float den = wi_t * qn + rowsum;
                const float dinv = __builtin_amdgcn_rcpf(fmaxf(fabsf(den), emt_t));
                float ssq = 0.f;
#pragma unroll
                for (int ef = 0; ef < 8; ++ef) { ai[ef] = (ae[ef] * wi_t + ai[ef]) * dinv; ssq += (ai[ef][0] * ai[ef][0] + ai[ef][1] * ai[ef][1]) + (ai[ef][2] * ai[ef][2] + ai[ef][3] * ai[ef][3]); }
                f32x4 nwv[8];
#pragma unroll
                for (int ef = 0; ef < 8; ++ef) nwv[ef] = *(const f32x4*)(a.mlstm_norm_w + h * 256 + 128 * eh + 16 * ef + 4 * g);
                ssq = xg_sum(ssq);
                if (g == 0) XCH[eh * 64 + t] = ssq;
                __syncthreads();
                const float rn = __builtin_amdgcn_rsqf((XCH[t] + XCH[64 + t]) * (1.0f / 256.0f) + NORM_EPS);
                bf16* orow = proj + (size_t)(b * SEQ + c * 64 + t) * NPROJ;
#pragma unroll
                for (int k2 = 0; k2 < 4; ++k2) { float r8[8];
#pragma unroll
                    for (int hi = 0; hi < 2; ++hi) { const int ef = 2 * k2 + hi; const f32x4 nw = nwv[ef]; const u32x2 mo = mo_pre[ef];
                        const float mof[4] = {bf_lo(mo.x), bf_hi(mo.x), bf_lo(mo.y), bf_hi(mo.y)};
#pragma unroll
                        for (int e2 = 0; e2 < 4; ++e2) r8[4 * hi + e2] = ai[ef][e2] * rn * nw[e2] * __builtin_amdgcn_rcpf(1.0f + __expf(-mof[e2])); }
                    if (!dry) *(u32x4*)(orow + PC_MV + h * 256 + 128 * eh + 32 * k2 + 8 * g) = pack8(r8); }
                if (hh == 0) {
                    f32x4 acc[8][2]; f32x4 accn = {0.f, 0.f, 0.f, 0.f};
#pragma unroll
                    for (int df = 0; df < 8; ++df) { acc[df][0] = (f32x4){0.f, 0.f, 0.f, 0.f}; acc[df][1] = (f32x4){0.f, 0.f, 0.f, 0.f}; }
#pragma unroll
                    for (int kk = 0; kk < 2; ++kk) {
                        const f32x4 wlo = *(const LAS f32x4*)(WL + 32 * kk + 4 * g), whi = *(const LAS f32x4*)(WL + 32 * kk + 16 + 4 * g);
                        const float wrow[8] = {wlo[0], wlo[1], wlo[2], wlo[3], whi[0], whi[1], whi[2], whi[3]};
                        bf16x8 bfr[2];
#pragma unroll
                        for (int ef = 0; ef < 2; ++ef) { const int col = 32 * wave + 16 * ef + 4 * p;
                            const bf16x8 raw = cat4(vtr(VT + (32 * kk + 4 * g + qp) * 544 + col * 2), vtr(VT + (32 * kk + 16 + 4 * g + qp) * 544 + col * 2));
                            float fv[8]; unpack8(__builtin_bit_cast(u32x4, raw), fv);
#pragma unroll
                            for (int e = 0; e < 8; ++e) fv[e] *= wrow[e];
                            const u32x4 pw = pack8(fv); bfr[ef] = __builtin_bit_cast(bf16x8, pw); }
                        float wc0[8];
#pragma unroll
                        for (int e = 0; e < 8; ++e) wc0[e] = (j == 0) ? wrow[e] : 0.f;
                        const u32x4 pwn = pack8(wc0); const bf16x8 bwn = __builtin_bit_cast(bf16x8, pwn);
#pragma unroll
                        for (int df = 0; df < 8; ++df) { const int col = 16 * df + 4 * p;
                            const bf16x8 af = cat4(vtr(KT + (32 * kk + 4 * g + qp) * 288 + col * 2), vtr(KT + (32 * kk + 16 + 4 * g + qp) * 288 + col * 2));
                            acc[df][0] = MFMA16(af, bfr[0], acc[df][0]); acc[df][1] = MFMA16(af, bfr[1], acc[df][1]);
                            if (df == wave) accn = MFMA16(af, bwn, accn); }
                    }
#pragma unroll
                    for (int ef = 0; ef < 2; ++ef) { const int e = 32 * wave + 16 * ef + j;
#pragma unroll
                        for (int df = 0; df < 8; ++df) { LAS u32x2* cp_ = (LAS u32x2*)(CP + e * 288 + (16 * df + 4 * g) * 2); const u32x2 old = *cp_; const f32x4 v = acc[df][ef];
                            u32x2 w; w.x = cvtpk(so_u * bf_lo(old.x) + v[0], so_u * bf_hi(old.x) + v[1]); w.y = cvtpk(so_u * bf_lo(old.y) + v[2], so_u * bf_hi(old.y) + v[3]); *cp_ = w; } }
                    if (j == 0) {
#pragma unroll
                        for (int rg = 0; rg < 4; ++rg) { const int d_ = 16 * wave + 4 * g + rg; NP[d_] = so_u * NP[d_] + accn[rg]; } }
                    mprev = m_u;
                }
                __syncthreads();
            }
        }
        for (int pidx = vcu; pidx < 256; pidx += G) {
            const AUnit ua{0, (pidx >> 5) & 7, 1, 0, pidx & 31, op0, pl0}, ub{1, (pidx >> 5) & 7, 1, 0, pidx & 31, op0, pl0};
            attn_pair<true>(proj, rcos, rsin, a.q_norm_w, mref, a.attn_norm_w, ua, ub, lds, op1, pl1, tid, dry);
        }
    REP_END
    xcd_barrier(bar);

    REP_BEGIN(6)
        pg8::Gemm g{proj + PC_MV, WoutT, MTOK, DM, DM, NPROJ}; pg8::StaticOrder S; S.init(MTOK, DM, G, bx);
        pg8::EpiRes1 E{a.x, a.out, H1b, sumsq, DM, dry};
        pg8::gemm_phase<pg8::EpiRes1, false>(lds, g, S, E);
    REP_END
    xcd_barrier(bar);

    REP_BEGIN(7)
        pg8::Gemm g{H1b, WguT, MTOK, NGU, DM, DM}; pg8::StaticOrder S; S.init(MTOK, NGU, G, bx);
        LAS float* rsl = (LAS float*)(lds + RING_BYTES);
        {
            float sv[8]; unsigned okm = 0u;
#pragma unroll
            for (int i = 0; i < 8; ++i) { pg8::Unit uu; const bool ok = S.next(i, uu); okm |= (ok ? 1u : 0u) << i; sv[i] = sumsq[(ok ? uu.pm : 0) * 256 + (tid & 255)]; }
#pragma unroll
            for (int i = 0; i < 8; ++i) if (tid < 256 && ((okm >> i) & 1u)) rsl[i * 256 + tid] = __builtin_amdgcn_rsqf(sv[i] * (1.0f / DM) + NORM_EPS);
        }
        __syncthreads();
        pg8::EpiSwiGLU E{FF, DFF, rsl, sumsq};
        pg8::gemm_phase<pg8::EpiSwiGLU, true>(lds, g, S, E);
        if (rep_ == 1) {
            const int nfull = (MTOK / 256) * (NGU / 256) - 5 * G;
            const int nidle = G - nfull;
            if (G == 256 ? (bx >= nfull) : true) {
                LAS float* scr = (LAS float*)(lds + wave * 16384);
                constexpr int I_DN = (DFF / 64) * (DM / 32);
                const int w0 = (G == 256) ? (bx - nfull) * NWAVES + wave : gw, nw = (G == 256) ? nidle * NWAVES : NGW;
                for (int it = w0; it < I_DN; it += nw) { const int nblk = DM / 32, kb = it / nblk, nb = it % nblk;
                    const TItem t{a.w_down, WdnT, nullptr, DM, DFF, nb * 32, nb * 32, kb * 64, 0}; f32x4 v[8]; float kq[8]; titem_load(t, v, kq, a.norm2_w, lane); titem_finish(t, v, kq, scr, lane); }
            }
        }
    REP_END
    xcd_barrier(bar);

    REP_BEGIN(8)
        pg8::Gemm g{FF, WdnT, MTOK, DM, DFF, DFF}; pg8::StaticOrder S; S.init(MTOK, DM, G, bx);
        pg8::EpiRes2 E{H1b, a.out, DM, dry};
        pg8::gemm_phase<pg8::EpiRes2, false>(lds, g, S, E);
    REP_END
}

extern "C" void kernel_launch(void* const* d_in, const int* in_sizes, int n_in, void* d_out, int out_size, void* d_ws, size_t ws_size, hipStream_t stream) {
    static int grid = 0;
    if (grid == 0) {
        if (n_in != 16 || in_sizes[0] != MTOK * DM || out_size != MTOK * DM || ws_size < WS_END) { fprintf(stderr, "kernel_launch: unexpected shapes (n_in %d in0 %d out %d ws %zu)\n", n_in, n_in > 0 ? in_sizes[0] : -1, out_size, ws_size); grid = -1; return; }
        int dev = 0, cus = 0;
        if (hipGetDevice(&dev) != hipSuccess || hipDeviceGetAttribute(&cus, hipDeviceAttributeMultiprocessorCount, dev) != hipSuccess || cus <= 0) cus = 256;
        if (hipFuncSetAttribute((const void*)hymba_fwd, hipFuncAttributeMaxDynamicSharedMemorySize, LDS_BYTES) != hipSuccess) { fprintf(stderr, "kernel_launch: hipFuncSetAttribute failed\n"); grid = -1; return; }
        (void)hipGetLastError();
        grid = cus;
    }
    if (grid < 0) return;
    if (hipMemsetAsync((char*)d_ws + WS_CTL, 0, CTL_ZERO_BYTES, stream) != hipSuccess) { fprintf(stderr, "kernel_launch: memset failed\n"); return; }
    Args a{};
    a.x = (const float*)d_in[0]; a.norm1_w = (const float*)d_in[1]; a.w_in = (const float*)d_in[2]; a.conv_w = (const float*)d_in[3]; a.conv_b = (const float*)d_in[4];
    a.igate_b = (const float*)d_in[5]; a.fgate_b = (const float*)d_in[6]; a.q_norm_w = (const float*)d_in[7]; a.k_norm_w = (const float*)d_in[8];
    a.mlstm_norm_w = (const float*)d_in[9]; a.attn_norm_w = (const float*)d_in[10]; a.w_out = (const float*)d_in[11]; a.norm2_w = (const float*)d_in[12];
    a.w_gate = (const float*)d_in[13]; a.w_up = (const float*)d_in[14]; a.w_down = (const float*)d_in[15];
    a.out = (float*)d_out; a.ws = (unsigned char*)d_ws; a.dry = (PROBE_PHASE >= 0) ? 1 : 0;
    hipLaunchKernelGGL(hymba_fwd, dim3(grid), dim3(NWAVES * 64), LDS_BYTES, stream, a);
}
```

Baseline: 836.3 us.

## Fold RMSNorm into projection epilogue, DMA attention tiles, restructure epilogues and barrier

After: 811.7 us. 1.03x faster.

```diff
diff --git a/kernel.hip b/kernel.hip
--- a/kernel.hip
+++ b/kernel.hip
@@ -27,6 +27,7 @@
 constexpr size_t WS_MSC = WS_SUMSQ + 32 * 1024;
 constexpr size_t WS_NC = WS_MSC + 8 * 1024;
 constexpr size_t WS_COS = 2 * MiB, WS_SIN = 3 * MiB;
+constexpr size_t WS_RSTD = 5 * MiB;
 constexpr size_t WS_WIN = 6 * MiB;
 constexpr size_t WS_KV = 6 * MiB;
 constexpr size_t WS_U = 30 * MiB;
@@ -34,7 +35,7 @@
 constexpr size_t WS_WOUT = 158 * MiB;
 constexpr size_t WS_WGU = 166 * MiB;
 constexpr size_t WS_WDN = 210 * MiB;
-constexpr size_t WS_OP0 = 38 * MiB;
+constexpr size_t WS_OP0 = 210 * MiB;
 constexpr size_t WS_OP1 = 232 * MiB;
 constexpr size_t WS_PL0 = 248 * MiB, WS_PL1 = WS_PL0 + 256 * 1024;
 constexpr size_t WS_END = 249 * MiB;
@@ -42,7 +43,7 @@
 
 constexpr int RING_BYTES = 131072;
 constexpr int MISC_OFF = 147456 - 256;
-constexpr int LDS_BYTES = 147456;
+constexpr int LDS_BYTES = 151552;
 
 __device__ __forceinline__ unsigned cvtpk(float lo, float hi) { f32x2 v = {lo, hi}; bf16x2_t b = __builtin_convertvector(v, bf16x2_t); return __builtin_bit_cast(unsigned, b); }
 __device__ __forceinline__ float bf_lo(unsigned w) { return __uint_as_float(w << 16); }
@@ -66,6 +67,9 @@
 __device__ __forceinline__ s16x4 vtr(const LAS unsigned char* p) { return __builtin_bit_cast(s16x4, __builtin_amdgcn_ds_read_tr16_b64_v4i16((LAS s16x4*)p)); }
 __device__ __forceinline__ bf16x8 cat4(s16x4 a, s16x4 b) { return (bf16x8){a[0], a[1], a[2], a[3], b[0], b[1], b[2], b[3]}; }
 #define LDS_WAIT() asm volatile("s_waitcnt lgkmcnt(0)" ::: "memory")
+#define VTR_ASM(dst, addr, off) asm volatile("ds_read_b64_tr_b16 %0, %1 offset:%2" : "=v"(dst) : "v"(addr), "n"(off))
+#define VTR_WAIT16(a, b) asm volatile("s_waitcnt lgkmcnt(0)" : "+v"(a[0]), "+v"(a[1]), "+v"(a[2]), "+v"(a[3]), "+v"(a[4]), "+v"(a[5]), "+v"(a[6]), "+v"(a[7]), \
+                                                             "+v"(b[0]), "+v"(b[1]), "+v"(b[2]), "+v"(b[3]), "+v"(b[4]), "+v"(b[5]), "+v"(b[6]), "+v"(b[7]))
 #define VM_WAIT() asm volatile("s_waitcnt vmcnt(0)" ::: "memory")
 #define SBAR() __builtin_amdgcn_sched_barrier(0)
 #define MFMA16(a, b, c) __builtin_amdgcn_mfma_f32_16x16x32_bf16((a), (b), (c), 0, 0, 0)
@@ -89,32 +93,35 @@
 };
 struct EpiBf16 {
     static constexpr bool PERM = true, HAS_INIT = false;
-    bf16* O; int ldc;
+    bf16* O; int ldc; const LAS float* rsl; const float* rstd;
     __device__ __forceinline__ void operator()(const f32x4 (&acc)[2][2][4][2], const Unit& u, int wr, int wc, int fr, int fq) const {
         const int row0 = u.pm * BM + wr * 64 + fr, col0 = u.pn * BM + wc * 32 + 8 * fq;
 #pragma unroll
         for (int ai = 0; ai < 2; ++ai)
 #pragma unroll
             for (int m = 0; m < 4; ++m) { bf16* rowp = O + (size_t)(row0 + ai * HALF + m * 16) * ldc + col0;
-#pragma unroll
-                for (int bj = 0; bj < 2; ++bj) { const f32x4 v0 = acc[ai][bj][m][0], v1 = acc[ai][bj][m][1];
+                const float rs = (u.ord < 8) ? rsl[u.ord * 256 + ai * HALF + wr * 64 + m * 16 + fr] : rstd[row0 + ai * HALF + m * 16];
+#pragma unroll
+                for (int bj = 0; bj < 2; ++bj) { const f32x4 v0 = acc[ai][bj][m][0] * rs, v1 = acc[ai][bj][m][1] * rs;
                     u32x4 w; w.x = cvtpk(v0[0], v0[1]); w.y = cvtpk(v0[2], v0[3]); w.z = cvtpk(v1[0], v1[1]); w.w = cvtpk(v1[2], v1[3]);
                     *(u32x4*)(rowp + bj * HALF) = w; } }
     }
 };
 struct EpiRes1 {
     static constexpr bool PERM = false, HAS_INIT = true;
-    const float* xres; float* out; bf16* h1b; float* sumsq; int ldc; bool dry;
+    const bf16* xres; float* out; bf16* h1b; float* sumsq; int ldc; bool dry;
     __device__ __forceinline__ void init(f32x4 (&acc)[2][2][4][2], const Unit& u, int wr, int wc, int fr, int fq) const {
-        const int col0 = u.pn * BM + wc * 32 + 4 * fq;
+        const int col0 = u.pn * BM + wc * 32 + ((fq & 1) ? 16 + 4 * (fq - 1) : 4 * fq);
 #pragma unroll
         for (int ai = 0; ai < 2; ++ai)
 #pragma unroll
             for (int m = 0; m < 4; ++m) { const size_t off = (size_t)(u.pm * BM + ai * HALF + wr * 64 + m * 16 + fr) * ldc + col0;
 #pragma unroll
-                for (int bj = 0; bj < 2; ++bj)
-#pragma unroll
-                    for (int n = 0; n < 2; ++n) acc[ai][bj][m][n] = __builtin_nontemporal_load((const f32x4*)(xres + off + bj * HALF + n * 16)); }
+                for (int bj = 0; bj < 2; ++bj) { const u32x4 w = __builtin_nontemporal_load((const u32x4*)(xres + off + bj * HALF));
+                    const auto sx = __builtin_amdgcn_permlane16_swap(w.x, w.z, false, false);
+                    const auto sy = __builtin_amdgcn_permlane16_swap(w.y, w.w, false, false);
+                    acc[ai][bj][m][0] = (f32x4){bf_lo(sx[0]), bf_hi(sx[0]), bf_lo(sy[0]), bf_hi(sy[0])};
+                    acc[ai][bj][m][1] = (f32x4){bf_lo(sx[1]), bf_hi(sx[1]), bf_lo(sy[1]), bf_hi(sy[1])}; } }
     }
     __device__ __forceinline__ void operator()(const f32x4 (&acc)[2][2][4][2], const Unit& u, int wr, int wc, int fr, int fq) const {
         const int col0 = u.pn * BM + wc * 32 + 4 * fq;
@@ -123,11 +130,12 @@
 #pragma unroll
             for (int m = 0; m < 4; ++m) { const int row = u.pm * BM + ai * HALF + wr * 64 + m * 16 + fr; const size_t off = (size_t)row * ldc + col0; float ss = 0.f;
 #pragma unroll
-                for (int bj = 0; bj < 2; ++bj)
-#pragma unroll
-                    for (int n = 0; n < 2; ++n) { const size_t o2 = off + bj * HALF + n * 16; const f32x4 h = acc[ai][bj][m][n];
-                        u32x2 w; w.x = cvtpk(h[0], h[1]); w.y = cvtpk(h[2], h[3]); if (!dry) { *(u32x2*)(h1b + o2) = w; }
-                        ss += (h[0] * h[0] + h[1] * h[1]) + (h[2] * h[2] + h[3] * h[3]); }
+                for (int bj = 0; bj < 2; ++bj) { const f32x4 h0 = acc[ai][bj][m][0], h1 = acc[ai][bj][m][1];
+                    const auto sx = __builtin_amdgcn_permlane16_swap(cvtpk(h0[0], h0[1]), cvtpk(h1[0], h1[1]), false, false);
+                    const auto sy = __builtin_amdgcn_permlane16_swap(cvtpk(h0[2], h0[3]), cvtpk(h1[2], h1[3]), false, false);
+                    u32x4 w; w.x = sx[0]; w.y = sy[0]; w.z = sx[1]; w.w = sy[1];
+                    if (!dry) { *(u32x4*)(h1b + (size_t)row * ldc + u.pn * BM + bj * HALF + wc * 32 + ((fq & 1) ? 16 + 4 * (fq - 1) : 4 * fq)) = w; }
+                    ss += ((h0[0] * h0[0] + h0[1] * h0[1]) + (h0[2] * h0[2] + h0[3] * h0[3])) + ((h1[0] * h1[0] + h1[1] * h1[1]) + (h1[2] * h1[2] + h1[3] * h1[3])); }
                 ss = xg_sum(ss);
                 if (fq == 0 && !dry) atomicAdd(sumsq + row, ss); }
     }
@@ -160,9 +168,12 @@
 #pragma unroll
             for (int m = 0; m < 4; ++m) { const size_t off = (size_t)(u.pm * BM + ai * HALF + wr * 64 + m * 16 + fr) * ldc + col0;
 #pragma unroll
-                for (int bj = 0; bj < 2; ++bj)
-#pragma unroll
-                    for (int n = 0; n < 2; ++n) { const u32x2 w = __builtin_nontemporal_load((const u32x2*)(h1b + off + bj * HALF + n * 16)); acc[ai][bj][m][n] = (f32x4){bf_lo(w.x), bf_hi(w.x), bf_lo(w.y), bf_hi(w.y)}; } }
+                for (int bj = 0; bj < 2; ++bj) {
+                    const u32x4 w = __builtin_nontemporal_load((const u32x4*)(h1b + off - 4 * fq + bj * HALF + ((fq & 1) ? 16 + 4 * (fq - 1) : 4 * fq)));
+                    const auto sx = __builtin_amdgcn_permlane16_swap(w.x, w.z, false, false);
+                    const auto sy = __builtin_amdgcn_permlane16_swap(w.y, w.w, false, false);
+                    acc[ai][bj][m][0] = (f32x4){bf_lo(sx[0]), bf_hi(sx[0]), bf_lo(sy[0]), bf_hi(sy[0])};
+                    acc[ai][bj][m][1] = (f32x4){bf_lo(sx[1]), bf_hi(sx[1]), bf_lo(sy[1]), bf_hi(sy[1])}; } }
     }
     __device__ __forceinline__ void operator()(const f32x4 (&acc)[2][2][4][2], const Unit& u, int wr, int wc, int fr, int fq) const {
         const int col0 = u.pn * BM + wc * 32 + 4 * fq;
@@ -173,7 +184,7 @@
 #pragma unroll
                 for (int bj = 0; bj < 2; ++bj)
 #pragma unroll
-                    for (int n = 0; n < 2; ++n) { if (!dry) __builtin_nontemporal_store(acc[ai][bj][m][n], (f32x4*)(out + off + bj * HALF + n * 16)); } }
+                    for (int n = 0; n < 2; ++n) { if (!dry) *(f32x4*)(out + off + bj * HALF + n * 16) = acc[ai][bj][m][n]; } }
     }
 };
 
@@ -314,6 +325,7 @@
         __builtin_amdgcn_s_waitcnt(0);
         unsigned nloc = b.st[0], nx = b.st[1];
         if (nloc == 0u) { xcd_barrier_complete(bar, b.x, nloc, nx); b.st[0] = nloc; b.st[1] = nx; }
+        __builtin_amdgcn_fence(__ATOMIC_ACQUIRE, "agent");
         const unsigned old = xb_add(&bar[XB_XSUB(b.x)], 1u);
         const unsigned gen = old / nloc;
         if (old + 1u == (gen + 1u) * nloc) {
@@ -323,12 +335,10 @@
             const unsigned tg = og / nx;
             if (og + 1u == (tg + 1u) * nx) xb_add(&bar[XB_TOPGEN], 1u);
             else XB_SPIN(xb_ld(&bar[XB_TOPGEN]) == tg, bar);
-            __builtin_amdgcn_fence(__ATOMIC_ACQUIRE, "agent");
             xb_add(&bar[XB_XGEN(b.x)], 1u);
             asm volatile("s_waitcnt vmcnt(0)" ::: "memory");
         } else {
-            XB_SPIN(xb_ld(&bar[XB_XGEN(b.x)]) == gen, bar);
-            __builtin_amdgcn_fence(__ATOMIC_ACQUIRE, "agent");
+            XB_SPIN(xb_ld(&bar[XB_TOPGEN]) == gen, bar);
             asm volatile("s_waitcnt vmcnt(0)" ::: "memory");
         }
     }
@@ -427,29 +437,6 @@
         *(LAS u32x4*)(tile + row * 544 + ch * 16) = vv[p]; }
 }
 
-__device__ __forceinline__ void q_prep(const bf16* qrow, const float* rcos, const float* rsin, const float* qnw, int tq, int g, bf16x8 (&qf)[4]) {
-    float q[4][8]; float ss = 0.f;
-#pragma unroll
-    for (int ks = 0; ks < 4; ++ks) { const u32x4 raw = *(const u32x4*)(qrow + 32 * ks + 8 * g); unpack8(raw, q[ks]);
-#pragma unroll
-        for (int e = 0; e < 8; ++e) ss += q[ks][e] * q[ks][e]; }
-    ss = xg_sum(ss);
-    const float rq = __builtin_amdgcn_rsqf(ss * (1.0f / 128.0f) + NORM_EPS);
-#pragma unroll
-    for (int ks = 0; ks < 2; ++ks) {
-        const int c0 = 32 * ks + 8 * g;
-#pragma unroll
-        for (int e4 = 0; e4 < 2; ++e4) {
-            const f32x4 cs = *(const f32x4*)(rcos + tq * 64 + c0 + 4 * e4), sn = *(const f32x4*)(rsin + tq * 64 + c0 + 4 * e4);
-            const f32x4 w1 = *(const f32x4*)(qnw + c0 + 4 * e4), w2 = *(const f32x4*)(qnw + 64 + c0 + 4 * e4);
-#pragma unroll
-            for (int e = 0; e < 4; ++e) { const float y1 = q[ks][4 * e4 + e] * rq * w1[e], y2 = q[ks + 2][4 * e4 + e] * rq * w2[e];
-                q[ks][4 * e4 + e] = y1 * cs[e] - y2 * sn[e]; q[ks + 2][4 * e4 + e] = y2 * cs[e] + y1 * sn[e]; }
-        }
-    }
-#pragma unroll
-    for (int ks = 0; ks < 4; ++ks) { const u32x4 w = pack8(q[ks]); qf[ks] = __builtin_bit_cast(bf16x8, w); }
-}
 struct AUnit { int b, h, d, r, n; bf16* po0; float* pl0; };
 template <bool FINAL>
 __device__ __forceinline__ void attn_pair(bf16* proj, const float* rcos, const float* rsin, const float* qnw, float mref, const float* anw, const AUnit& ua, const AUnit& ub,
@@ -459,20 +446,18 @@
     const int team = wave >> 2, w4 = wave & 3;
     const int b = team ? ub.b : ua.b, h = team ? ub.h : ua.h, d = team ? ub.d : ua.d, r = team ? ub.r : ua.r, n = team ? ub.n : ua.n;
     bf16* po0 = team ? ub.po0 : ua.po0; float* pl0 = team ? ub.pl0 : ua.pl0;
-    LAS unsigned char* lds = lds_all + team * 36864;
+    LAS unsigned char* lds = lds_all + team * 65536;
     const int j = lane & 15, g = lane >> 4, qp = j >> 2, p = lane & 3;
-    const int tt = tid & 255, srow = tt >> 4, sch = tt & 15;
-    const bf16* kcol = proj + (size_t)b * SEQ * NPROJ + PC_AK + h * 128 + sch * 8;
-    const bf16* vcol = kcol + (PC_AV - PC_AK);
     const int kt0 = (n == 0) ? 4 : 0;
-    const int sub0 = 128 * (n - 1) + srow;
-    u32x4 rk[2][2], rv[2][2];
-#define AT_ISSUE(set, t) do { const int tc_ = ((t) < 8) ? (t) : 7; _Pragma("unroll") for (int hh_ = 0; hh_ < 2; ++hh_) { const size_t tok_ = (size_t)((sub0 + 32 * tc_ + 16 * hh_) * d + r); \
-        rk[set][hh_] = *(const u32x4*)(kcol + tok_ * NPROJ); rv[set][hh_] = *(const u32x4*)(vcol + tok_ * NPROJ); } } while (0)
-#define AT_WRITE(set, t) do { LAS unsigned char* Kn_ = lds + ((t) & 1) * 18432; _Pragma("unroll") for (int hh_ = 0; hh_ < 2; ++hh_) { \
-        *(LAS u32x4*)(Kn_ + (srow + 16 * hh_) * 288 + sch * 16) = rk[set][hh_]; *(LAS u32x4*)(Kn_ + 9216 + (srow + 16 * hh_) * 288 + sch * 16) = rv[set][hh_]; } } while (0)
+    const int l4 = lane >> 4, pc = lane & 15;
+    const bf16* kbase = proj + (size_t)b * SEQ * NPROJ + PC_AK + h * 128;
+#define AT_DMA(t, slot) do { const int tc_ = ((t) < 8) ? (t) : 7; LAS unsigned char* slot_ = lds + (slot) * 16384; \
+        _Pragma("unroll") for (int i_ = 0; i_ < 2; ++i_) { const int q_ = 2 * w4 + i_; const int row_ = 4 * q_ + l4; \
+            const bf16* kr_ = kbase + (size_t)((128 * (n - 1) + 32 * tc_ + row_) * d + r) * NPROJ; \
+            __builtin_amdgcn_global_load_lds((const unsigned*)(kr_ + 8 * (pc ^ (row_ & 15))), (LAS unsigned*)(slot_ + q_ * 1024), 16, 0, 0); \
+            __builtin_amdgcn_global_load_lds((const unsigned*)(kr_ + (PC_AV - PC_AK) + 8 * (pc ^ ((row_ & 7) << 1))), (LAS unsigned*)(slot_ + 8192 + q_ * 1024), 16, 0, 0); } } while (0)
 #define WG_BAR() do { asm volatile("s_waitcnt lgkmcnt(0)" ::: "memory"); __builtin_amdgcn_s_barrier(); asm volatile("" ::: "memory"); } while (0)
-    AT_ISSUE(0, kt0); AT_ISSUE(1, kt0 + 1);
+    AT_DMA(kt0, 0); AT_DMA(kt0 + 1, 1); AT_DMA(kt0 + 2, 2);
     bf16x8 qf[2][4]; int qi[2]; int tq[2];
     const int G0 = w4, G1 = 7 - w4;
     qi[0] = 16 * G0 + j; qi[1] = 16 * G1 + j; tq[0] = (128 * n + qi[0]) * d + r; tq[1] = (128 * n + qi[1]) * d + r;
@@ -481,9 +466,7 @@
     for (int gi = 0; gi < 2; ++gi) { const bf16* qrow = proj + (size_t)(b * SEQ + tq[gi]) * NPROJ + PC_AQ + h * 128 + 8 * g;
 #pragma unroll
         for (int ks = 0; ks < 4; ++ks) qf[gi][ks] = *(const bf16x8*)(qrow + 32 * ks); }
-    AT_WRITE(0, kt0);
     for (int kb_ = 0; kb_ < kt0; ++kb_) WG_BAR();
-    WG_BAR();
     float l_run[2] = {0.f, 0.f};
     f32x4 o[2][8];
     if (FINAL) {
@@ -514,40 +497,46 @@
                     x[e] = valid ? pe : 0.f; ps += x[e]; } \
                 l_run[gi] += ps; \
                 const u32x4 pw = pack8(x); pb[gi] = __builtin_bit_cast(bf16x8, pw); } while (0)
-#define AT_ONE(gi, kt) do { \
+#define AT_ONE(gi, kt, sl) do { \
             f32x4 sA = {0.f, 0.f, 0.f, 0.f}, sB = {0.f, 0.f, 0.f, 0.f}; \
             _Pragma("unroll") for (int ks = 0; ks < 4; ++ks) { \
-                const bf16x8 k0 = *(const LAS bf16x8*)(Kt + j * 288 + (32 * ks + 8 * g) * 2), k1 = *(const LAS bf16x8*)(Kt + (16 + j) * 288 + (32 * ks + 8 * g) * 2); \
+                const bf16x8 k0 = *(const LAS bf16x8*)(Kt + j * 256 + (((4 * ks + g) ^ j) << 4)), k1 = *(const LAS bf16x8*)(Kt + (16 + j) * 256 + (((4 * ks + g) ^ j) << 4)); \
                 sA = MFMA16(k0, qf[gi][ks], sA); sB = MFMA16(k1, qf[gi][ks], sB); } \
+            s16x4 va_[8], vb_[8]; \
+            _Pragma("unroll") for (int nf = 0; nf < 8; ++nf) { const unsigned ad_ = vaddr_ + (((2 * nf + (p >> 1)) ^ vsw_) << 4); VTR_ASM(va_[nf], ad_, (sl) * 16384 + 8192); VTR_ASM(vb_[nf], ad_, (sl) * 16384 + 8192 + 4096); } \
             bf16x8 pb[2]; AT_SM(gi, kt, sA, sB); \
-            _Pragma("unroll") for (int nf = 0; nf < 8; ++nf) { \
-                const s16x4 a0 = vtr(Vt + (4 * g + qp) * 288 + (16 * nf + 4 * p) * 2), a1 = vtr(Vt + (16 + 4 * g + qp) * 288 + (16 * nf + 4 * p) * 2); \
-                o[gi][nf] = MFMA16(cat4(a0, a1), pb[gi], o[gi][nf]); } } while (0)
-#define AT_STEP(kt, setn, setw) do { \
-        LAS unsigned char* Kt = lds + ((kt) & 1) * 18432; LAS unsigned char* Vt = Kt + 9216; \
-        AT_ISSUE(setn, (kt) + 2); \
+            VTR_WAIT16(va_, vb_); \
+            _Pragma("unroll") for (int nf = 0; nf < 8; ++nf) o[gi][nf] = MFMA16(cat4(va_[nf], vb_[nf]), pb[gi], o[gi][nf]); } while (0)
+#define AT_STEP(kt, sl) do { \
+        LAS unsigned char* Kt = lds + (sl) * 16384; LAS unsigned char* Vt = Kt + 8192; \
+        asm volatile("s_waitcnt vmcnt(8)" ::: "memory");        \
+        WG_BAR();                                               \
         const bool act0 = (kt) >= lo0 && (kt) <= lo0 + 4, act1 = (kt) >= lo1 && (kt) <= lo1 + 4; \
         if (act0 && act1) { \
             f32x4 sA[2], sB[2]; sA[0] = (f32x4){0.f, 0.f, 0.f, 0.f}; sA[1] = sA[0]; sB[0] = sA[0]; sB[1] = sA[0]; \
             _Pragma("unroll") for (int ks = 0; ks < 4; ++ks) { \
-                const bf16x8 k0 = *(const LAS bf16x8*)(Kt + j * 288 + (32 * ks + 8 * g) * 2), k1 = *(const LAS bf16x8*)(Kt + (16 + j) * 288 + (32 * ks + 8 * g) * 2); \
+                const bf16x8 k0 = *(const LAS bf16x8*)(Kt + j * 256 + (((4 * ks + g) ^ j) << 4)), k1 = *(const LAS bf16x8*)(Kt + (16 + j) * 256 + (((4 * ks + g) ^ j) << 4)); \
                 sA[0] = MFMA16(k0, qf[0][ks], sA[0]); sB[0] = MFMA16(k1, qf[0][ks], sB[0]); sA[1] = MFMA16(k0, qf[1][ks], sA[1]); sB[1] = MFMA16(k1, qf[1][ks], sB[1]); } \
+            s16x4 va_[8], vb_[8]; \
+            _Pragma("unroll") for (int nf = 0; nf < 8; ++nf) { const unsigned ad_ = vaddr_ + (((2 * nf + (p >> 1)) ^ vsw_) << 4); VTR_ASM(va_[nf], ad_, (sl) * 16384 + 8192); VTR_ASM(vb_[nf], ad_, (sl) * 16384 + 8192 + 4096); } \
             bf16x8 pb[2]; \
             AT_SM(0, kt, sA[0], sB[0]); AT_SM(1, kt, sA[1], sB[1]); \
-            _Pragma("unroll") for (int nf = 0; nf < 8; ++nf) { \
-                const s16x4 a0 = vtr(Vt + (4 * g + qp) * 288 + (16 * nf + 4 * p) * 2), a1 = vtr(Vt + (16 + 4 * g + qp) * 288 + (16 * nf + 4 * p) * 2); \
-                const bf16x8 vf = cat4(a0, a1); \
+            VTR_WAIT16(va_, vb_); \
+            _Pragma("unroll") for (int nf = 0; nf < 8; ++nf) { const bf16x8 vf = cat4(va_[nf], vb_[nf]); \
                 o[0][nf] = MFMA16(vf, pb[0], o[0][nf]); o[1][nf] = MFMA16(vf, pb[1], o[1][nf]); } \
-        } else if (act0) { AT_ONE(0, kt); } else if (act1) { AT_ONE(1, kt); } \
-        if ((kt) + 1 < 8) AT_WRITE(setw, (kt) + 1); \
-        WG_BAR(); } while (0)
+        } else if (act0) { AT_ONE(0, kt, sl); } else if (act1) { AT_ONE(1, kt, sl); } \
+        AT_DMA((kt) + 3, ((sl) + 3) & 3);                      \
+        } while (0)
+    const int vsw_ = ((4 * g + qp) & 7) << 1;
+    const unsigned vaddr_ = (unsigned)(size_t)lds + (unsigned)((4 * g + qp) * 256 + (p & 1) * 8);
 #pragma unroll 1
-    for (int kt = kt0; kt < 8; kt += 2) { AT_STEP(kt, 0, 1); AT_STEP(kt + 1, 1, 0); }
+    for (int kt = kt0; kt < 8; kt += 4) { AT_STEP(kt, 0); AT_STEP(kt + 1, 1); AT_STEP(kt + 2, 2); AT_STEP(kt + 3, 3); }
+    asm volatile("s_waitcnt vmcnt(0)" ::: "memory");
+    WG_BAR();
 #undef AT_STEP
 #undef AT_ONE
 #undef AT_SM
-#undef AT_ISSUE
-#undef AT_WRITE
+#undef AT_DMA
     f32x4 anwv[8];
     if (FINAL) {
 #pragma unroll
@@ -595,7 +584,7 @@
     const int G = gridDim.x; const int bx = blockIdx.x; const int vcu = (G % 8 == 0) ? (bx % 8) * (G / 8) + bx / 8 : bx;
     unsigned char* ws = a.ws;
     unsigned* ctl = (unsigned*)(ws + WS_CTL);
-    float* gli = (float*)(ws + WS_GLI); float* glf = (float*)(ws + WS_GLF); float* sumsq = (float*)(ws + WS_SUMSQ);
+    float* gli = (float*)(ws + WS_GLI); float* glf = (float*)(ws + WS_GLF); float* sumsq = (float*)(ws + WS_SUMSQ); float* rstdb = (float*)(ws + WS_RSTD);
     float* msc_g = (float*)(ws + WS_MSC); float* msc_ml = msc_g + 512; float* msc_mp = msc_g + 1024;
     float* ncb = (float*)(ws + WS_NC);
     float* rcos = (float*)(ws + WS_COS); float* rsin = (float*)(ws + WS_SIN);
@@ -611,21 +600,13 @@
 
     REP_BEGIN(0)
         for (int i = gt; i < MTOK; i += NGT) sumsq[i] = 0.f;
-        for (int i = gt; i < SEQ * 64; i += NGT) {
-            const int pos = i >> 6, fi = i & 63;
-            const float invf = (float)exp2(-(double)fi * (13.287712379549449 / 64.0));
-            const float ang = (float)pos * invf;
-            const double rev = (double)ang * 0.15915494309189535; const double fr_ = rev - rint(rev);
-            const float ar = (float)(fr_ * 6.283185307179586);
-            rcos[i] = cosf(ar); rsin[i] = sinf(ar);
-        }
         {
             LAS float* scr = (LAS float*)(lds + wave * 16384);
             constexpr int I_IN = (DM / 64) * (NPROJ / 32), I_OUT = (DM / 64) * (DM / 32), I_GU = (DM / 64) * (NGU / 32), I_DN = (DFF / 64) * (DM / 32);
             constexpr int NITEMS = I_IN + I_OUT + I_GU;
             auto decode = [&](int it) -> TItem {
                 TItem t; int r = it;
-                if (r < I_IN) { const int nblk = NPROJ / 32, kb = r / nblk, nb = r % nblk; t = TItem{a.w_in, WinT, nullptr, INW, DM, win_src_col(nb * 32), nb * 32, kb * 64, 0}; return t; } r -= I_IN;
+                if (r < I_IN) { const int nblk = NPROJ / 32, kb = r / nblk, nb = r % nblk; t = TItem{a.w_in, WinT, a.norm1_w, INW, DM, win_src_col(nb * 32), nb * 32, kb * 64, 0}; return t; } r -= I_IN;
                 if (r < I_OUT) { const int nblk = DM / 32, kb = r / nblk, nb = r % nblk; t = TItem{a.w_out, WoutT, nullptr, DM, DM, nb * 32, nb * 32, kb * 64, 1}; return t; } r -= I_OUT;
                 { const int nblk = NGU / 32, kb = r / nblk, nb = r % nblk; const int nd = nb * 32, pn = nd >> 8, j = nd & 255;
                     t = TItem{(j < 128) ? a.w_gate : a.w_up, WguT, a.norm2_w, DFF, DM, pn * 128 + (j & 127), nd, kb * 64, 0}; return t; }
@@ -662,7 +643,8 @@
             const float rstd = __builtin_amdgcn_rsqf(wave_sum(s) * (1.0f / DM) + NORM_EPS);
             u32x2* o8 = (u32x2*)(Ub + (size_t)m * DM) + lane;
 #pragma unroll
-            for (int j = 0; j < 8; ++j) { v[j] = v[j] * rstd * w1v[j]; u32x2 w; w.x = cvtpk(v[j][0], v[j][1]); w.y = cvtpk(v[j][2], v[j][3]); o8[64 * j] = w; }
+            for (int j = 0; j < 8; ++j) { u32x2 w; w.x = cvtpk(v[j][0], v[j][1]); w.y = cvtpk(v[j][2], v[j][3]); o8[64 * j] = w; v[j] = v[j] * rstd * w1v[j]; }
+            if (lane == 0) rstdb[m] = rstd;
             float z = 0.f;
 #pragma unroll 1
             for (int gi = 0; gi < 8; ++gi) { float t = 0.f;
@@ -675,12 +657,28 @@
                 else { const float fp = 15.0f * tanhf((z + a.fgate_b[hh]) * (1.0f / 15.0f)); glf[m * 4 + hh] = -log1pf(expf(-fp)); }
             }
         }
+        for (int i = gt; i < SEQ * 64; i += NGT) {
+            const int pos = i >> 6, fi = i & 63;
+            const float invf = (float)exp2(-(double)fi * (13.287712379549449 / 64.0));
+            const float ang = (float)pos * invf;
+            const double rev = (double)ang * 0.15915494309189535; const double fr_ = rev - rint(rev);
+            const float ar = (float)(fr_ * 6.283185307179586);
+            rcos[i] = cosf(ar); rsin[i] = sinf(ar);
+        }
     REP_END
     xcd_barrier(bar);
 
     REP_BEGIN(1)
         pg8::Gemm g{Ub, WinT, MTOK, NPROJ, DM, DM}; pg8::StaticOrder S; S.init(MTOK, NPROJ, G, bx);
-        pg8::EpiBf16 E{proj, NPROJ};
+        LAS float* rsl = (LAS float*)(lds + RING_BYTES);
+        {   float sv[8]; unsigned okm = 0u;
+#pragma unroll
+            for (int i = 0; i < 8; ++i) { pg8::Unit uu; const bool ok = S.next(i, uu); okm |= (ok ? 1u : 0u) << i; sv[i] = rstdb[(ok ? uu.pm : 0) * 256 + (tid & 255)]; }
+#pragma unroll
+            for (int i = 0; i < 8; ++i) if (tid < 256 && ((okm >> i) & 1u)) rsl[i * 256 + tid] = sv[i];
+        }
+        __syncthreads();
+        pg8::EpiBf16 E{proj, NPROJ, rsl, rstdb};
         pg8::gemm_phase<pg8::EpiBf16, true>(lds, g, S, E);
     REP_END
     xcd_barrier(bar);
@@ -732,7 +730,8 @@
             conv_finish<true>(rawA, a.conv_w, a.conv_b, c0, 512 + h * 128, 1.0f, wA, KW, tid); v_store(vA, VT, tid);
             conv_finish<true>(rawB, a.conv_w, a.conv_b, c0 + 1, 512 + h * 128, 1.0f, wB, KW + 64 * 288, tid); v_store(vB, VT + 64 * 544, tid);
             __syncthreads();
-            f32x4 acc[8][2];
+            f32x4 acc[8][2]; f32x4 accn = {0.f, 0.f, 0.f, 0.f};
+            const unsigned one2 = ((lane & 15) == 0) ? 0x3F803F80u : 0u; const bf16x8 bones = __builtin_bit_cast(bf16x8, (u32x4){one2, one2, one2, one2});
 #pragma unroll
             for (int df = 0; df < 8; ++df) { acc[df][0] = (f32x4){0.f, 0.f, 0.f, 0.f}; acc[df][1] = (f32x4){0.f, 0.f, 0.f, 0.f}; }
 #pragma unroll
@@ -744,17 +743,20 @@
 #pragma unroll
                 for (int df = 0; df < 8; ++df) { const int col = 16 * df + 4 * p;
                     const bf16x8 af = cat4(vtr(KW + (32 * kk + 4 * g + qp) * 288 + col * 2), vtr(KW + (32 * kk + 16 + 4 * g + qp) * 288 + col * 2));
-                    acc[df][0] = MFMA16(af, bfr[0], acc[df][0]); acc[df][1] = MFMA16(af, bfr[1], acc[df][1]); }
+                    acc[df][0] = MFMA16(af, bfr[0], acc[df][0]); acc[df][1] = MFMA16(af, bfr[1], acc[df][1]);
+                    if (df == wave) accn = MFMA16(af, bones, accn); }
             }
+            if ((lane & 15) == 0) *(f32x4*)(ncb + u * 128 + 16 * wave + 4 * g) = accn;
+            __syncthreads();
 #pragma unroll
             for (int ef = 0; ef < 2; ++ef) { const int e = 32 * wave + 16 * ef + (lane & 15);
 #pragma unroll
                 for (int df = 0; df < 8; ++df) { const f32x4 v = acc[df][ef]; u32x2 w; w.x = cvtpk(v[0], v[1]); w.y = cvtpk(v[2], v[3]);
-                    *(u32x2*)(kvT + ((size_t)u * 256 + e) * 128 + 16 * df + 4 * g) = w; } }
-            if (tid < 128) { float nsum = 0.f;
-#pragma unroll 8
-                for (int l = 0; l < 128; ++l) nsum += __uint_as_float((unsigned)(*(const LAS unsigned short*)(KW + l * 288 + tid * 2)) << 16);
-                ncb[u * 128 + tid] = nsum; }
+                    *(LAS u32x2*)(lds + e * 272 + (16 * df + 4 * g) * 2) = w; } }
+            __syncthreads();
+#pragma unroll
+            for (int i = 0; i < 8; ++i) { const int c_ = tid + 512 * i; const int row = c_ >> 4, ch = c_ & 15;
+                *(u32x4*)(kvT + ((size_t)u * 256 + row) * 128 + ch * 8) = *(const LAS u32x4*)(lds + row * 272 + ch * 16); }
             __syncthreads();
         }
     REP_END
@@ -815,6 +817,7 @@
           mref = fminf(128.0f * 1.02f * 0.08838834764831845f * 1.4426950408889634f * bq * bk, 60.0f); }
         LAS unsigned char* QT = lds; LAS unsigned char* KT = lds + 18432; LAS unsigned char* VT = lds + 36864;
         LAS float* NP = (LAS float*)(lds + 71680); LAS float* XCH = (LAS float*)(lds + 72192); LAS unsigned char* CP = lds + 72704;
+        LAS float* RS = (LAS float*)(lds + 147456);
         LAS float* WL = (LAS float*)(lds + 146432);
         const int j = lane & 15, g = lane >> 4, qp = j >> 2, p = lane & 3;
         const int tf = wave & 3, eh = wave >> 2;
@@ -838,6 +841,7 @@
                 const float pm = scan_max64(bvec, lane);
                 const float Mv = fmaxf(mprev, pm);
                 const float wiv = __expf(mprev - Mv), emtv = __expf(-cf - Mv);
+                if (wave == 0) { RS[lane] = bvec; RS[64 + lane] = Mv; RS[128 + lane] = wiv; RS[192 + lane] = emtv; }
                 float so_u = 0.f, m_u = 0.f;
                 if (hh == 0) {
                     const float gsum = __shfl(cf, 63);
@@ -866,7 +870,7 @@
                 for (int ef = 0; ef < 8; ++ef) mo_pre[ef] = *(const u32x2*)(orow_ + PC_MO + h * 256 + 128 * eh + 16 * ef + 4 * g);
                 __syncthreads();
                 const int t = 16 * tf + j;
-                const float M_t = __shfl(Mv, t), wi_t = __shfl(wiv, t), emt_t = __shfl(emtv, t);
+                const float M_t = RS[64 + t], wi_t = RS[128 + t], emt_t = RS[192 + t];
                 bf16x8 qf[4];
 #pragma unroll
                 for (int ks = 0; ks < 4; ++ks) qf[ks] = *(const LAS bf16x8*)(QT + t * 288 + (32 * ks + 8 * g) * 2);
@@ -876,8 +880,9 @@
                     f32x4 sa = {0.f, 0.f, 0.f, 0.f};
 #pragma unroll
                     for (int ks = 0; ks < 4; ++ks) { const bf16x8 kfr = *(const LAS bf16x8*)(KT + (16 * sf + j) * 288 + (32 * ks + 8 * g) * 2); sa = MFMA16(kfr, qf[ks], sa); }
-#pragma unroll
-                    for (int rg = 0; rg < 4; ++rg) { const int sidx = 16 * sf + 4 * g + rg; const float bs = __shfl(bvec, sidx);
+                    const f32x4 bs4 = *(const LAS f32x4*)(RS + 16 * sf + 4 * g);
+#pragma unroll
+                    for (int rg = 0; rg < 4; ++rg) { const int sidx = 16 * sf + 4 * g + rg; const float bs = bs4[rg];
                         const float pv = (sidx <= t) ? __expf(bs - M_t) : 0.f; sp[sf][rg] = sa[rg] * pv; rowsum += sp[sf][rg]; }
                 }
                 bf16x8 pb[2];
@@ -975,7 +980,7 @@
 
     REP_BEGIN(6)
         pg8::Gemm g{proj + PC_MV, WoutT, MTOK, DM, DM, NPROJ}; pg8::StaticOrder S; S.init(MTOK, DM, G, bx);
-        pg8::EpiRes1 E{a.x, a.out, H1b, sumsq, DM, dry};
+        pg8::EpiRes1 E{Ub, a.out, H1b, sumsq, DM, dry};
         pg8::gemm_phase<pg8::EpiRes1, false>(lds, g, S, E);
     REP_END
     xcd_barrier(bar);
```
